# Performance work log

Measured on AMD Instinct MI355X. Metric: run time of the kernel, lower is better.

## Reference

```python
"""Hybrid decoder trunk: DEPTH layers, each a parallel-branch token-mixing sub-layer followed by a squared-ReLU MLP.

Token-mixing sub-layer (Griffin-style parallel merge):
  h = RMSNorm(x)
  [C, B, a, u, v, gA, gB] = split(h @ W_in)
  branch A (short gated conv, LFM2/Hymba style):  yA = B * causal_depthwise_conv3(C * a)
  branch B (chunked gMLP spatial gating):          yB = gelu(u) * (W_s[head] @ LN(gelu(v)) + b)   within 128-position chunks,
                                                   W_s masked lower-triangular (causal)
  merged = sigmoid(gA) * yA + sigmoid(gB) * yB
  x = x + merged @ W_out
Channel mixer: x = x + relu(RMSNorm(x) @ W1)^2 @ W2
Final RMSNorm.

Input  x: (BATCH, SEQ, D_MODEL) float32
Output  : (BATCH, SEQ, D_MODEL)
"""
import jax, jax.numpy as jnp
from jax import lax

D_MODEL = 1024
BATCH = 8
SEQ = 4096
DEPTH = 4

CONV_WIDTH = 3
CONV_DIM = D_MODEL
SGU_DIM = D_MODEL
SGU_HEADS = 8
SGU_HEAD_DIM = SGU_DIM // SGU_HEADS
CHUNK = 128
N_BRANCHES = 2
D_FF = 4 * D_MODEL
IN_COLS = 3 * CONV_DIM + 2 * SGU_DIM + N_BRANCHES * D_MODEL
EPS = 1e-6


SPLIT_POINTS = [
    CONV_DIM,
    2 * CONV_DIM,
    3 * CONV_DIM,
    3 * CONV_DIM + SGU_DIM,
    3 * CONV_DIM + 2 * SGU_DIM,
    3 * CONV_DIM + 2 * SGU_DIM + D_MODEL,
]


def rms_norm(x, g):
    xf = x.astype(jnp.float32)
    y = xf * lax.rsqrt(jnp.mean(xf * xf, axis=-1, keepdims=True) + EPS)
    return (y * g.astype(jnp.float32)).astype(x.dtype)


def layer_norm(x, g, b):
    xf = x.astype(jnp.float32)
    mu = jnp.mean(xf, axis=-1, keepdims=True)
    xc = xf - mu
    var = jnp.mean(xc * xc, axis=-1, keepdims=True)
    y = xc * lax.rsqrt(var + EPS) * g.astype(jnp.float32) + b.astype(jnp.float32)
    return y.astype(x.dtype)


def causal_depthwise_conv(z, w):
    """z: (B, S, C); w: (CONV_WIDTH, C). y[t] = sum_k w[k] * z[t - (CONV_WIDTH-1) + k]."""
    seq = z.shape[1]
    zp = jnp.pad(z, ((0, 0), (CONV_WIDTH - 1, 0), (0, 0)))
    y = w[0] * zp[:, 0:seq]
    for k in range(1, CONV_WIDTH):
        y = y + w[k] * zp[:, k:k + seq]
    return y


def chunked_spatial_gating(u, v, w_s, b_s, ln_g, ln_b):
    """u, v: (B, S, SGU_DIM); w_s: (H, CHUNK, CHUNK); b_s: (H, CHUNK).
    Within each chunk of CHUNK positions: out[t] = u[t] * (sum_{s<=t} W_s[t, s] vn[s] + b[t])."""
    bsz, seq, _ = v.shape
    n_chunks = seq // CHUNK
    vn = layer_norm(v, ln_g, ln_b).reshape(bsz, n_chunks, CHUNK, SGU_HEADS, SGU_HEAD_DIM)
    causal_mask = jnp.tril(jnp.ones((CHUNK, CHUNK), dtype=w_s.dtype))
    mixed = jnp.einsum('hts,bnshd->bnthd', w_s * causal_mask, vn)
    mixed = mixed + jnp.transpose(b_s)[None, None, :, :, None]
    return u * mixed.reshape(bsz, seq, SGU_DIM)


def setup_inputs(seed: int = 0) -> dict:
    key = jax.random.key(seed)
    ks = jax.random.split(key, 14)
    f32 = jnp.float32
    x = jax.random.normal(ks[0], (BATCH, SEQ, D_MODEL), f32)
    norm_mix = 1.0 + 0.02 * jax.random.normal(ks[1], (DEPTH, D_MODEL), f32)
    w_in = jax.random.normal(ks[2], (DEPTH, D_MODEL, IN_COLS), f32) * D_MODEL ** -0.5
    conv_w = jax.random.normal(ks[3], (DEPTH, CONV_WIDTH, CONV_DIM), f32) * CONV_WIDTH ** -0.5
    sgu_w = jax.random.normal(ks[4], (DEPTH, SGU_HEADS, CHUNK, CHUNK), f32) * CHUNK ** -0.5
    sgu_b = 1.0 + 0.02 * jax.random.normal(ks[5], (DEPTH, SGU_HEADS, CHUNK), f32)
    sgu_ln_g = 1.0 + 0.02 * jax.random.normal(ks[6], (DEPTH, SGU_DIM), f32)
    sgu_ln_b = 0.02 * jax.random.normal(ks[7], (DEPTH, SGU_DIM), f32)
    w_out = jax.random.normal(ks[8], (DEPTH, D_MODEL, D_MODEL), f32) * D_MODEL ** -0.5
    norm_mlp = 1.0 + 0.02 * jax.random.normal(ks[9], (DEPTH, D_MODEL), f32)
    w_ff1 = jax.random.normal(ks[10], (DEPTH, D_MODEL, D_FF), f32) * D_MODEL ** -0.5
    w_ff2 = jax.random.normal(ks[11], (DEPTH, D_FF, D_MODEL), f32) * D_FF ** -0.5
    final_norm = 1.0 + 0.02 * jax.random.normal(ks[12], (D_MODEL,), f32)
    return {
        "x": x, "norm_mix": norm_mix, "w_in": w_in, "conv_w": conv_w,
        "sgu_w": sgu_w, "sgu_b": sgu_b, "sgu_ln_g": sgu_ln_g, "sgu_ln_b": sgu_ln_b,
        "w_out": w_out, "norm_mlp": norm_mlp, "w_ff1": w_ff1, "w_ff2": w_ff2,
        "final_norm": final_norm,
    }


def reference(x, norm_mix, w_in, conv_w, sgu_w, sgu_b, sgu_ln_g, sgu_ln_b,
              w_out, norm_mlp, w_ff1, w_ff2, final_norm):
    for l in range(DEPTH):
        h = rms_norm(x, norm_mix[l])
        proj = jnp.einsum('bsd,dc->bsc', h, w_in[l])
        c_gate, b_gate, a_in, u, v, g_a, g_b = jnp.split(proj, SPLIT_POINTS, axis=-1)
        y_a = b_gate * causal_depthwise_conv(c_gate * a_in, conv_w[l])
        y_b = chunked_spatial_gating(jax.nn.gelu(u), jax.nn.gelu(v), sgu_w[l], sgu_b[l],
                                     sgu_ln_g[l], sgu_ln_b[l])
        merged = jax.nn.sigmoid(g_a) * y_a + jax.nn.sigmoid(g_b) * y_b
        x = x + jnp.einsum('bsd,de->bse', merged, w_out[l])
        h = rms_norm(x, norm_mlp[l])
        hid = jnp.square(jax.nn.relu(jnp.einsum('bsd,df->bsf', h, w_ff1[l])))
        x = x + jnp.einsum('bsf,fd->bsd', hid, w_ff2[l])
    return rms_norm(x, final_norm)
```

## Files before the change

kernel.hip:

```cpp
#include <hip/hip_runtime.h>
#include <hip/hip_cooperative_groups.h>
#include <cstdio>
#include <cstdint>
namespace cg = cooperative_groups;
namespace pg8 {
#define PG8_LAS __attribute__((address_space(3)))
typedef unsigned short bf16_t;
typedef short bf16x8 __attribute__((ext_vector_type(8)));
typedef float f32x4 __attribute__((ext_vector_type(4)));
typedef unsigned u32x4 __attribute__((ext_vector_type(4)));
constexpr int BM = 256, BK = 64, HALF = 128, HTB = HALF * BK * 2  , STAGE_BYTES = 8 * HTB, NXCD = 8, WGM = 8;

__host__ __device__ __forceinline__ int lds_byte(int r, int c) { const int st = (r >> 4) * 2 + (c >> 5), rr = r & 15, cc = c & 31, ob = rr * 64 + cc * 2; return st * 1024 + (ob ^ (((ob >> 9) & 1) << 5)); }
__host__ __device__ __forceinline__ void stage_rc(int b, int& R, int& C) { const int st = b / 1024, sb = b % 1024, swz = sb ^ (((sb >> 9) & 1) << 5); R = (st >> 1) * 16 + swz / 64; C = (st & 1) * 32 + (swz % 64) / 2; }
__host__ __device__ __forceinline__ int perm32(int rho) { const int n = rho >> 4, i = rho & 15; return 8 * (i >> 2) + 4 * n + (i & 3); }

struct Unit { int pm, pn; };
struct Gemm { const bf16_t* A; const bf16_t* Bt; int M, N, K; };

struct StaticOrder {
    int nM, nN, nwg, G, c;
    __host__ __device__ void init(int M, int N, int G_, int c_) { nM = M / BM; nN = N / BM; nwg = nM * nN; G = G_; c = c_; }
    __host__ __device__ bool next(int i, Unit& u) const {
        const long L = (long)i * G + c; if (L >= nwg) return false;
        int wgid = (int)L; { const int q = nwg / NXCD, r = nwg % NXCD, xcd = wgid % NXCD, off = wgid / NXCD; wgid = (xcd < r ? xcd * (q + 1) : r * (q + 1) + (xcd - r) * q) + off; }
        const int nig = WGM * nN, gid = wgid / nig, fm = gid * WGM, gsz = (nM - fm) < WGM ? (nM - fm) : WGM;
        u.pm = fm + ((wgid % nig) % gsz); u.pn = (wgid % nig) / gsz; return true;
    }
    __device__ __forceinline__ void a_ready(const Unit&) const {}
    __device__ __forceinline__ void done(const Unit&) const {}
};

struct GemmL { const bf16_t* A; const bf16_t* Bt; int M, N, K, lda; };
__device__ __forceinline__ unsigned cvt_pk_bf16(float lo, float hi) { unsigned r; asm volatile("v_cvt_pk_bf16_f32 %0, %1, %2" : "=v"(r) : "v"(lo), "v"(hi)); return r; }
__device__ __forceinline__ float bf_lo(unsigned w) { return __uint_as_float(w << 16); }
__device__ __forceinline__ float bf_hi(unsigned w) { return __uint_as_float(w & 0xffff0000u); }
__device__ __forceinline__ float sigm(float x) { return __builtin_amdgcn_rcpf(1.f + __builtin_amdgcn_exp2f(-1.4426950408889634f * x)); }
__device__ __forceinline__ float gelu_t(float x) { const float u = x * (1.5957691216057308f + 0.0713548162726f * x * x); return x * __builtin_amdgcn_rcpf(1.f + __builtin_amdgcn_exp2f(-1.4426950408889634f * u)); }
__device__ __forceinline__ f32x4 sigm4(f32x4 v) { return (f32x4){sigm(v[0]), sigm(v[1]), sigm(v[2]), sigm(v[3])}; }
__device__ __forceinline__ f32x4 gelu4(f32x4 v) { return (f32x4){gelu_t(v[0]), gelu_t(v[1]), gelu_t(v[2]), gelu_t(v[3])}; }
__device__ __forceinline__ u32x4 pack8(f32x4 a, f32x4 b) { u32x4 w; w.x = cvt_pk_bf16(a[0], a[1]); w.y = cvt_pk_bf16(a[2], a[3]); w.z = cvt_pk_bf16(b[0], b[1]); w.w = cvt_pk_bf16(b[2], b[3]); return w; }
__device__ __forceinline__ float hsum4(f32x4 a) { return (a[0] + a[1]) + (a[2] + a[3]); }
constexpr float EPS = 1e-6f;
constexpr int DM = 1024, PW = 4096;
__device__ __forceinline__ float row_rstd(const float* ssx, int row, int fq) {
    const f32x4 p = *(const f32x4*)(ssx + (size_t)row * 16 + 4 * fq);
    float s = hsum4(p); s += __shfl_xor(s, 16); s += __shfl_xor(s, 32);
    return rsqrtf(s * (1.0f / DM) + EPS);
}
struct EpiIn {
    static constexpr int PERM = 2; static constexpr bool AFTER_DRAIN = false;
    bf16_t* P; const float* ssx; float* lnp;
    __device__ __forceinline__ void operator()(const f32x4 (&acc)[2][2][4][2], const Unit& u, int wr, int wc, int fr, int fq) const {
        const int row0 = u.pm * BM + wr * 64 + fr, type = u.pn >> 3, j = u.pn & 7, cb = wc * 32 + 8 * fq;
#pragma unroll
        for (int ai = 0; ai < 2; ++ai)
#pragma unroll
            for (int m = 0; m < 4; ++m) {
                const int row = row0 + ai * HALF + m * 16; const float rs = row_rstd(ssx, row, fq);
                const f32x4 x0 = acc[ai][0][m][0] * rs, x1 = acc[ai][0][m][1] * rs, y0 = acc[ai][1][m][0] * rs, y1 = acc[ai][1][m][1] * rs;
                bf16_t* rp = P + (size_t)row * PW;
                if (type == 3) {
                    const f32x4 a0 = gelu4(x0), a1 = gelu4(x1), b0 = gelu4(y0), b1 = gelu4(y1);
                    float s = (hsum4(a0) + hsum4(a1)) + (hsum4(b0) + hsum4(b1));
                    float q = (hsum4(a0 * a0) + hsum4(a1 * a1)) + (hsum4(b0 * b0) + hsum4(b1 * b1));
                    s += __shfl_xor(s, 16); s += __shfl_xor(s, 32); q += __shfl_xor(q, 16); q += __shfl_xor(q, 32);
                    *(u32x4*)(rp + 3072 + 256 * j + 2 * cb) = pack8(a0, a1); *(u32x4*)(rp + 3072 + 256 * j + 2 * cb + 8) = pack8(b0, b1);
                    if (fq == 0) { float* lp = lnp + ((size_t)row * 16 + j * 4 + wc) * 2; lp[0] = s; lp[1] = q; }
                } else {
                    f32x4 o0, o1;
                    if (type == 0) { o0 = x0 * y0; o1 = x1 * y1; }
                    else if (type == 1) { o0 = x0 * sigm4(y0); o1 = x1 * sigm4(y1); }
                    else { o0 = gelu4(x0) * sigm4(y0); o1 = gelu4(x1) * sigm4(y1); }
                    *(u32x4*)(rp + type * 1024 + 128 * j + cb) = pack8(o0, o1);
                }
            }
    }
};
struct EpiRes {
    static constexpr int PERM = 2; static constexpr bool AFTER_DRAIN = false;
    bf16_t* X; float* ssx;
    __device__ __forceinline__ void operator()(const f32x4 (&acc)[2][2][4][2], const Unit& u, int wr, int wc, int fr, int fq) const {
        const int row0 = u.pm * BM + wr * 64 + fr, col0 = u.pn * BM + wc * 64 + 16 * fq;
#pragma unroll
        for (int ai = 0; ai < 2; ++ai)
#pragma unroll
            for (int m = 0; m < 4; ++m) {
                const int row = row0 + ai * HALF + m * 16; float q = 0.f;
#pragma unroll
                for (int bj = 0; bj < 2; ++bj) {
                    bf16_t* p = X + (size_t)row * DM + col0 + bj * 8; const u32x4 o = *(const u32x4*)p;
                    const f32x4 v0 = acc[ai][bj][m][0] + (f32x4){bf_lo(o.x), bf_hi(o.x), bf_lo(o.y), bf_hi(o.y)};
                    const f32x4 v1 = acc[ai][bj][m][1] + (f32x4){bf_lo(o.z), bf_hi(o.z), bf_lo(o.w), bf_hi(o.w)};
                    q += hsum4(v0 * v0) + hsum4(v1 * v1);
                    *(u32x4*)p = pack8(v0, v1);
                }
                q += __shfl_xor(q, 16); q += __shfl_xor(q, 32);
                if (fq == 0) ssx[(size_t)row * 16 + u.pn * 4 + wc] = q;
            }
    }
};
struct EpiFF1 {
    static constexpr int PERM = 2; static constexpr bool AFTER_DRAIN = false;
    bf16_t* H; const float* ssx;
    __device__ __forceinline__ void operator()(const f32x4 (&acc)[2][2][4][2], const Unit& u, int wr, int wc, int fr, int fq) const {
        const int row0 = u.pm * BM + wr * 64 + fr, col0 = u.pn * BM + wc * 64 + 16 * fq;
#pragma unroll
        for (int ai = 0; ai < 2; ++ai)
#pragma unroll
            for (int m = 0; m < 4; ++m) {
                const int row = row0 + ai * HALF + m * 16; const float rs = row_rstd(ssx, row, fq);
#pragma unroll
                for (int bj = 0; bj < 2; ++bj) {
                    f32x4 v0 = acc[ai][bj][m][0] * rs, v1 = acc[ai][bj][m][1] * rs;
                    v0 = __builtin_elementwise_max(v0, (f32x4){0.f, 0.f, 0.f, 0.f}); v1 = __builtin_elementwise_max(v1, (f32x4){0.f, 0.f, 0.f, 0.f});
                    *(u32x4*)(H + (size_t)row * 4096 + col0 + bj * 8) = pack8(v0 * v0, v1 * v1);
                }
            }
    }
};
template <class Epi, class Sched, bool ALIGN_EPI = false, bool SP2 = false>
__device__ __forceinline__ void gemm_phase(PG8_LAS unsigned char* lds, const GemmL g, const Sched& S, const Epi& E) {
    int tid_ = threadIdx.x; asm volatile("" : "+v"(tid_));
    const int tid = tid_, wid = __builtin_amdgcn_readfirstlane(tid >> 6), lane = tid & 63, wr = wid >> 2, wc = wid & 3, fr = lane & 15, fq = lane >> 4;
    const int K = g.K, nt = K / BK, lda = g.lda;
    unsigned voffA[2], voffB[2];
#pragma unroll
    for (int i = 0; i < 2; ++i) { int R, C; stage_rc(tid * 16 + i * 8192, R, C); const int Rb = Epi::PERM == 2 ? (64 * (R >> 5) + 16 * ((R >> 2) & 3) + 4 * ((R >> 4) & 1) + (R & 3)) : Epi::PERM ? ((R & ~31) + perm32(R & 31)) : R;
        voffA[i] = (unsigned)(R * lda + C) * 2u; voffB[i] = (unsigned)(Rb * K + C) * 2u; }
    const size_t kstep = (size_t)(BK * 2);
    const size_t hstepA = (size_t)HALF * lda * 2, hstepB = Epi::PERM == 2 ? (size_t)8 * K * 2 : (size_t)HALF * K * 2;
    const size_t tstepA = 2 * hstepA, tstepB = (size_t)BM * K * 2;
    const unsigned ldsw = (unsigned)wid * 1024u;
    const int aoff = lds_byte(wr * 64 + fr, fq * 8), boff = lds_byte(wc * 32 + fr, fq * 8);
#define PG8_SA(b, h) (((b) * 2 + (h)) * HTB)
#define PG8_SB(b, h) ((4 + (b) * 2 + (h)) * HTB)
#define PG8_STAGE(bufoff, gbase, voff) do { _Pragma("unroll") for (int _i = 0; _i < 2; ++_i) \
        __builtin_amdgcn_global_load_lds((const unsigned*)((const char*)(gbase) + (voff)[_i]), (PG8_LAS unsigned*)(lds + (bufoff) + ldsw + _i * 8192), 16, 0, 0); } while (0)
#define PG8_LDA(dst, b, h) do { _Pragma("unroll") for (int m = 0; m < 4; ++m) _Pragma("unroll") for (int k = 0; k < 2; ++k) dst[m][k] = *(const PG8_LAS bf16x8*)(lds + PG8_SA(b, h) + aoff + m * 2048 + k * 1024); } while (0)
#define PG8_LDB(dst, b, h) do { _Pragma("unroll") for (int n = 0; n < 2; ++n) _Pragma("unroll") for (int k = 0; k < 2; ++k) dst[n][k] = *(const PG8_LAS bf16x8*)(lds + PG8_SB(b, h) + boff + n * 2048 + k * 1024); } while (0)
#define PG8_MMA(ai, bj, At, Bt) do { __builtin_amdgcn_s_setprio(1); _Pragma("unroll") for (int m = 0; m < 4; ++m) _Pragma("unroll") for (int n = 0; n < 2; ++n) _Pragma("unroll") for (int k = 0; k < 2; ++k) \
        acc[ai][bj][m][n] = __builtin_amdgcn_mfma_f32_16x16x32_bf16(Bt[n][k], At[m][k], acc[ai][bj][m][n], 0, 0, 0); __builtin_amdgcn_s_setprio(0); } while (0)
#define PG8_WAIT_V(n) asm volatile("s_waitcnt vmcnt(" #n ")" ::: "memory")
#define PG8_WAIT_L(n) asm volatile("s_waitcnt lgkmcnt(" #n ")" ::: "memory")
#define PG8_BAR __builtin_amdgcn_s_barrier()
#define PG8_SCHED __builtin_amdgcn_sched_barrier(0)
    Unit cur, nxt; int ui = 0;
    if (!S.next(0, cur)) return;
    f32x4 acc[2][2][4][2];
#pragma unroll
    for (int a = 0; a < 2; ++a)
#pragma unroll
        for (int b = 0; b < 2; ++b)
#pragma unroll
            for (int m = 0; m < 4; ++m)
#pragma unroll
                for (int n = 0; n < 2; ++n) acc[a][b][m][n] = (f32x4){0.f, 0.f, 0.f, 0.f};
    bf16x8 At[4][2], B0[2][2], B1[2][2];
    const char* cA = (const char*)g.A + (size_t)cur.pm * tstepA; const char* cB = (const char*)g.Bt + (size_t)cur.pn * tstepB;
    S.a_ready(cur);
    if constexpr (SP2) {
        PG8_STAGE(PG8_SB(0, 0), cB, voffB); PG8_STAGE(PG8_SB(0, 1), cB + hstepB, voffB); PG8_STAGE(PG8_SA(0, 0), cA, voffA); PG8_STAGE(PG8_SA(0, 1), cA + hstepA, voffA);
        if (wr == 1) PG8_BAR;
        PG8_WAIT_V(2); PG8_BAR;
        PG8_STAGE(PG8_SB(1, 0), cB + kstep, voffB); PG8_STAGE(PG8_SA(1, 0), cA + kstep, voffA); PG8_STAGE(PG8_SB(1, 1), cB + hstepB + kstep, voffB);
        PG8_WAIT_V(6); PG8_BAR;
    } else {
        PG8_STAGE(PG8_SB(0, 0), cB, voffB); PG8_STAGE(PG8_SA(0, 0), cA, voffA); PG8_STAGE(PG8_SB(0, 1), cB + hstepB, voffB); PG8_STAGE(PG8_SA(0, 1), cA + hstepA, voffA);
        if (wr == 1) PG8_BAR;
        PG8_WAIT_V(4); PG8_BAR;
        PG8_STAGE(PG8_SB(1, 0), cB + kstep, voffB); PG8_STAGE(PG8_SA(1, 0), cA + kstep, voffA); PG8_STAGE(PG8_SB(1, 1), cB + hstepB + kstep, voffB);
        PG8_WAIT_V(6); PG8_BAR;
    }
    for (;;) {
        const bool has_next = S.next(ui + 1, nxt);
        const char* nA = has_next ? (const char*)g.A + (size_t)nxt.pm * tstepA : cA; const char* nB = has_next ? (const char*)g.Bt + (size_t)nxt.pn * tstepB : cB;
        for (int t = 0; t < nt; t += 2) {
            const bool last = (t == nt - 2);
            const char* a1 = cA + (size_t)(t + 1) * kstep;
            const char* a2 = last ? nA : cA + (size_t)(t + 2) * kstep; const char* b2 = last ? nB : cB + (size_t)(t + 2) * kstep;
            const char* a3 = a2 + kstep; const char* b3 = b2 + kstep;
            if (last && has_next) S.a_ready(nxt);
            if constexpr (SP2) {
            PG8_LDB(B0, 0, 0); PG8_LDB(B1, 0, 1); PG8_SCHED; PG8_LDA(At, 0, 0); PG8_STAGE(PG8_SA(1, 1), a1 + hstepA, voffA);
            PG8_WAIT_V(8); PG8_WAIT_L(0); PG8_BAR; PG8_MMA(0, 0, At, B0); PG8_MMA(0, 1, At, B1); PG8_BAR; PG8_SCHED;
            PG8_LDA(At, 0, 1); PG8_STAGE(PG8_SB(0, 0), b2, voffB); PG8_STAGE(PG8_SB(0, 1), b2 + hstepB, voffB); PG8_STAGE(PG8_SA(0, 0), a2, voffA);
            PG8_WAIT_V(8); PG8_WAIT_L(0); PG8_BAR; PG8_MMA(1, 0, At, B0); PG8_MMA(1, 1, At, B1); PG8_BAR; PG8_SCHED;
            PG8_LDB(B0, 1, 0); PG8_LDB(B1, 1, 1); PG8_SCHED; PG8_LDA(At, 1, 0); PG8_STAGE(PG8_SA(0, 1), a2 + hstepA, voffA);
            PG8_WAIT_V(8); PG8_WAIT_L(0); PG8_BAR; PG8_MMA(0, 0, At, B0); PG8_MMA(0, 1, At, B1); PG8_BAR; PG8_SCHED;
            PG8_LDA(At, 1, 1); PG8_STAGE(PG8_SB(1, 0), b3, voffB); PG8_STAGE(PG8_SB(1, 1), b3 + hstepB, voffB); PG8_STAGE(PG8_SA(1, 0), a3, voffA);
            PG8_WAIT_V(8); PG8_WAIT_L(0); PG8_BAR; PG8_MMA(1, 0, At, B0); PG8_MMA(1, 1, At, B1); PG8_BAR; PG8_SCHED;
            } else {
            PG8_LDB(B0, 0, 0); PG8_SCHED; PG8_LDA(At, 0, 0); PG8_STAGE(PG8_SA(1, 1), a1 + hstepA, voffA);
            PG8_WAIT_L(8); PG8_BAR; PG8_WAIT_L(0); PG8_MMA(0, 0, At, B0); PG8_BAR; PG8_SCHED;
            PG8_LDB(B1, 0, 1); PG8_STAGE(PG8_SB(0, 0), b2, voffB);
            PG8_BAR; PG8_WAIT_L(0); PG8_MMA(0, 1, At, B1); PG8_BAR;
            PG8_LDA(At, 0, 1); PG8_STAGE(PG8_SA(0, 0), a2, voffA);
            PG8_BAR; PG8_WAIT_L(0); PG8_MMA(1, 0, At, B0); PG8_BAR; PG8_SCHED;
            PG8_STAGE(PG8_SB(0, 1), b2 + hstepB, voffB);
            PG8_WAIT_V(6); PG8_BAR; PG8_MMA(1, 1, At, B1); PG8_BAR;
            PG8_LDB(B0, 1, 0); PG8_SCHED; PG8_LDA(At, 1, 0); PG8_STAGE(PG8_SA(0, 1), a2 + hstepA, voffA);
            PG8_WAIT_L(8); PG8_BAR; PG8_WAIT_L(0); PG8_MMA(0, 0, At, B0); PG8_BAR; PG8_SCHED;
            PG8_LDB(B1, 1, 1); PG8_STAGE(PG8_SB(1, 0), b3, voffB);
            PG8_BAR; PG8_WAIT_L(0); PG8_MMA(0, 1, At, B1); PG8_BAR;
            PG8_LDA(At, 1, 1); PG8_STAGE(PG8_SA(1, 0), a3, voffA);
            PG8_BAR; PG8_WAIT_L(0); PG8_MMA(1, 0, At, B0); PG8_BAR; PG8_SCHED;
            PG8_STAGE(PG8_SB(1, 1), b3 + hstepB, voffB);
            PG8_WAIT_V(6); PG8_BAR; PG8_MMA(1, 1, At, B1); PG8_BAR;
            }
        }
        if constexpr (ALIGN_EPI) { if (wr == 0) PG8_BAR; }
        if constexpr (!Epi::AFTER_DRAIN) { E(acc, cur, wr, wc, fr, fq); S.done(cur); }
        if (!has_next) break;
#pragma unroll
        for (int a = 0; a < 2; ++a)
#pragma unroll
            for (int b = 0; b < 2; ++b)
#pragma unroll
                for (int m = 0; m < 4; ++m)
#pragma unroll
                    for (int n = 0; n < 2; ++n) acc[a][b][m][n] = (f32x4){0.f, 0.f, 0.f, 0.f};
        cur = nxt; cA = nA; cB = nB; ++ui;
        if constexpr (ALIGN_EPI) { if (wr == 1) PG8_BAR; }
    }
    PG8_WAIT_V(0);
    if constexpr (!ALIGN_EPI) { if (wr == 0) PG8_BAR; }
    PG8_BAR;
    if constexpr (Epi::AFTER_DRAIN) { E.fused(acc, cur, wr, wc, fr, fq, lds, wid, lane); S.done(cur); }
#undef PG8_SA
#undef PG8_SB
#undef PG8_STAGE
#undef PG8_LDA
#undef PG8_LDB
#undef PG8_MMA
#undef PG8_WAIT_V
#undef PG8_WAIT_L
#undef PG8_BAR
#undef PG8_SCHED
}
}
using pg8::bf16_t; using pg8::bf16x8; using pg8::f32x4; using pg8::u32x4;
#define LAS __attribute__((address_space(3)))
typedef float f32x2 __attribute__((ext_vector_type(2)));
typedef unsigned u32x2 __attribute__((ext_vector_type(2)));
#define LDS_WAIT() asm volatile("s_waitcnt lgkmcnt(0)" ::: "memory")

constexpr int BATCH = 8, SEQ = 4096, D = 1024, NIN = 7168, FF = 4096, DEPTH = 4, CHUNK = 128, NH = 8;
constexpr int M = BATCH * SEQ;
constexpr int NWAVES = 8, NTHR = 512;
constexpr size_t MiB = 1u << 20;
constexpr size_t WS_WIN = 0;
constexpr size_t WS_WOUT = 56 * MiB;
constexpr size_t WS_W1 = 64 * MiB;
constexpr size_t WS_W2 = 96 * MiB;
constexpr size_t WS_SGU = 128 * MiB;
constexpr size_t WS_SSX = 129 * MiB;
constexpr size_t WS_LNP = 131 * MiB;
constexpr size_t WS_XB = 136 * MiB;
constexpr size_t WS_P = 200 * MiB;
constexpr size_t WS_CTL = 456 * MiB, CTL_BYTES = 65536;
constexpr size_t WS_END = 457 * MiB;
constexpr int LDS_XB = 139264;
constexpr int LDS_BYTES = 140288;

__device__ __forceinline__ float wave_sum(float v) {
#pragma unroll
    for (int o = 1; o < 64; o <<= 1) v += __shfl_xor(v, o);
    return v;
}
__device__ __forceinline__ int inv_map_in(int src) {
    const int sec = src >> 10, ch = src & 1023;
    if (sec == 4) return 6144 + ch;
    const int type = (sec == 0 || sec == 2) ? 0 : (sec == 1 || sec == 5) ? 1 : 2, half = (sec == 2 || sec == 5 || sec == 6) ? 1 : 0;
    const int j = ch >> 7, r = ch & 127;
    return type * 2048 + 256 * j + 16 * (r >> 3) + 8 * half + (r & 7);
}
template <bool MAP> __device__ __forceinline__ void transpose_item(const float* W, int N, int n0src, const float* gk, bf16_t* WT, int K, int n0dst, int k0, LAS float* scr, int lane) {
#pragma unroll
    for (int i = 0; i < 32; ++i) { const int kk = 2 * i + (lane >> 5); float v = W[(size_t)(k0 + kk) * N + n0src + (lane & 31)]; if (gk) v *= gk[k0 + kk]; scr[kk * 33 + (lane & 31)] = v; }
    LDS_WAIT(); asm volatile("" ::: "memory");
    const int c = lane & 7;
#pragma unroll
    for (int jj = 0; jj < 4; ++jj) { const int n = (lane >> 3) + 8 * jj; const LAS float* s = scr + (8 * c) * 33 + n;
        u32x4 o; o.x = pg8::cvt_pk_bf16(s[0 * 33], s[1 * 33]); o.y = pg8::cvt_pk_bf16(s[2 * 33], s[3 * 33]); o.z = pg8::cvt_pk_bf16(s[4 * 33], s[5 * 33]); o.w = pg8::cvt_pk_bf16(s[6 * 33], s[7 * 33]);
        *(u32x4*)(WT + (size_t)(MAP ? inv_map_in(n0src + n) : n0dst + n) * K + k0 + 8 * c) = o; }
    LDS_WAIT(); asm volatile("" ::: "memory");
}

struct Args { const float* in[13]; float* out; unsigned char* ws; };

__device__ __forceinline__ void p0_prologue(const Args& a, LAS unsigned char* lds) {
    const int tid = threadIdx.x, lane = tid & 63, wave = __builtin_amdgcn_readfirstlane(tid >> 6);
    const int gw = blockIdx.x * NWAVES + wave, NGW = gridDim.x * NWAVES;
    LAS float* scr = (LAS float*)(lds + wave * 16384);
    const float* norm_mix = a.in[1]; const float* w_in = a.in[2]; const float* w_out = a.in[8]; const float* norm_mlp = a.in[9]; const float* w_ff1 = a.in[10]; const float* w_ff2 = a.in[11];
    bf16_t* WIN = (bf16_t*)(a.ws + WS_WIN); bf16_t* WOUT = (bf16_t*)(a.ws + WS_WOUT); bf16_t* W1 = (bf16_t*)(a.ws + WS_W1); bf16_t* W2 = (bf16_t*)(a.ws + WS_W2);
    constexpr int I_IN = 16 * (NIN / 32), I_OUT = 16 * (D / 32), I_1 = 16 * (FF / 32), I_2 = (FF / 64) * (D / 32), I_L = I_IN + I_OUT + I_1 + I_2;
    for (int it = gw; it < DEPTH * I_L; it += NGW) {
        const int l = it / I_L; int r = it % I_L;
        if (r < I_IN) { const int kb = r / (NIN / 32), nb = r % (NIN / 32); transpose_item<true>(w_in + (size_t)l * D * NIN, NIN, 32 * nb, norm_mix + l * D, WIN + (size_t)l * NIN * D, D, 32 * nb, 64 * kb, scr, lane); continue; } r -= I_IN;
        if (r < I_OUT) { const int kb = r / (D / 32), nb = r % (D / 32); transpose_item<false>(w_out + (size_t)l * D * D, D, 32 * nb, nullptr, WOUT + (size_t)l * D * D, D, 32 * nb, 64 * kb, scr, lane); continue; } r -= I_OUT;
        if (r < I_1) { const int kb = r / (FF / 32), nb = r % (FF / 32); transpose_item<false>(w_ff1 + (size_t)l * D * FF, FF, 32 * nb, norm_mlp + l * D, W1 + (size_t)l * FF * D, D, 32 * nb, 64 * kb, scr, lane); continue; } r -= I_1;
        { const int kb = r / (D / 32), nb = r % (D / 32); transpose_item<false>(w_ff2 + (size_t)l * FF * D, D, 32 * nb, nullptr, W2 + (size_t)l * D * FF, FF, 32 * nb, 64 * kb, scr, lane); }
    }
    const float* x = a.in[0]; bf16_t* XB = (bf16_t*)(a.ws + WS_XB); float* ssx = (float*)(a.ws + WS_SSX);
    for (int m = gw; m < M; m += NGW) {
        const f32x4* xr = (const f32x4*)(x + (size_t)m * D) + lane; float s = 0.f; f32x4 v[4];
#pragma unroll
        for (int j = 0; j < 4; ++j) { v[j] = xr[64 * j]; s += pg8::hsum4(v[j] * v[j]); }
        s = wave_sum(s);
        u32x2* o = (u32x2*)(XB + (size_t)m * D) + lane;
#pragma unroll
        for (int j = 0; j < 4; ++j) { u32x2 w; w.x = pg8::cvt_pk_bf16(v[j][0], v[j][1]); w.y = pg8::cvt_pk_bf16(v[j][2], v[j][3]); o[64 * j] = w; }
        if (lane < 16) ssx[(size_t)m * 16 + lane] = lane == 0 ? s : 0.f;
    }
    const float* sw = a.in[4]; bf16_t* SG = (bf16_t*)(a.ws + WS_SGU);
    for (int e = blockIdx.x * NTHR + tid; e < DEPTH * NH * CHUNK * CHUNK / 4; e += gridDim.x * NTHR) {
        const f32x4 v = *((const f32x4*)sw + e); const int s0 = (e * 4) & 127, t = ((e * 4) >> 7) & 127;
        u32x2 w; w.x = pg8::cvt_pk_bf16(s0 <= t ? v[0] : 0.f, s0 + 1 <= t ? v[1] : 0.f); w.y = pg8::cvt_pk_bf16(s0 + 2 <= t ? v[2] : 0.f, s0 + 3 <= t ? v[3] : 0.f);
        *((u32x2*)SG + e) = w;
    }
}

constexpr int VN_STRIDE = 272;
constexpr int MX_STRIDE = 132;
constexpr int LDS_VN = 0, LDS_MX = 128 * VN_STRIDE, LDS_ST = LDS_MX + 128 * MX_STRIDE * 4;
constexpr int LDS_WS = LDS_ST + 1024;
static_assert(LDS_WS + 128 * VN_STRIDE <= LDS_XB, "mixer LDS map");
#define MIX_BAR() do { asm volatile("s_waitcnt lgkmcnt(0)" ::: "memory"); __builtin_amdgcn_s_barrier(); asm volatile("" ::: "memory"); } while (0)
#define UNP0(r) ((f32x4){pg8::bf_lo(r.x), pg8::bf_hi(r.x), pg8::bf_lo(r.y), pg8::bf_hi(r.y)})
#define UNP1(r) ((f32x4){pg8::bf_lo(r.z), pg8::bf_hi(r.z), pg8::bf_lo(r.w), pg8::bf_hi(r.w)})
__device__ __forceinline__ void mixer_phase(LAS unsigned char* lds, bf16_t* P, const float* lnp, const float* lng, const float* lnb, const bf16_t* Wsb, const float* bs, const float* cw) {
    int tid_ = threadIdx.x; asm volatile("" : "+v"(tid_));
    const int tid = tid_, lane = tid & 63, w = __builtin_amdgcn_readfirstlane(tid >> 6), fr = lane & 15, fq = lane >> 4;
    const int dc = tid & 15, sr = tid >> 4;
    const int h = blockIdx.x & 7, bh = blockIdx.x >> 3, nbh = ((int)gridDim.x - h + 7) >> 3, d0 = h * 128 + 8 * dc;
    const int NCH = M / CHUNK;
    LAS f32x2* ST = (LAS f32x2*)(lds + LDS_ST);
    float bsv[8];
#pragma unroll
    for (int i = 0; i < 8; ++i) bsv[i] = bs[h * 128 + 16 * i + fr];
#pragma unroll
    for (int j = 0; j < 4; ++j) { const int t = sr + 32 * j; *(LAS u32x4*)(lds + LDS_WS + t * VN_STRIDE + dc * 16) = *(const u32x4*)(Wsb + (size_t)(h * 128 + t) * 128 + 8 * dc); }
    const f32x4 g0 = *(const f32x4*)(lng + d0), g1 = *(const f32x4*)(lng + d0 + 4), b0 = *(const f32x4*)(lnb + d0), b1 = *(const f32x4*)(lnb + d0 + 4);
    f32x4 w0[2], w1[2], w2[2];
#pragma unroll
    for (int k = 0; k < 2; ++k) { w0[k] = *(const f32x4*)(cw + d0 + 4 * k); w1[k] = *(const f32x4*)(cw + 1024 + d0 + 4 * k); w2[k] = *(const f32x4*)(cw + 2048 + d0 + 4 * k); }
    u32x4 nraw[4]; f32x4 nst[2];
    int cn = bh;
    if (cn < NCH) {
#pragma unroll
        for (int j = 0; j < 4; ++j) nraw[j] = *(const u32x4*)(P + (size_t)(cn * CHUNK + sr + 32 * j) * pg8::PW + 3072 + d0);
        const f32x4* p = (const f32x4*)(lnp + (size_t)(cn * CHUNK + (tid >> 2)) * 32 + 8 * (tid & 3)); nst[0] = p[0]; nst[1] = p[1];
    }
    for (; cn < NCH; cn += nbh) {
        const int row0 = cn * CHUNK;
        u32x4 pc0[4], pc1[4], pc2[4], pbg[4], pug[4];
        const u32x4 zero = (u32x4){0u, 0u, 0u, 0u};
#pragma unroll
        for (int j = 0; j < 4; ++j) {
            const int t = sr + 32 * j, pos = (cn & 31) * CHUNK + t; const bf16_t* rp = P + (size_t)(row0 + t) * pg8::PW + d0;
            pc0[j] = *(const u32x4*)rp; pc1[j] = pos >= 1 ? *(const u32x4*)(rp - pg8::PW) : zero; pc2[j] = pos >= 2 ? *(const u32x4*)(rp - 2 * pg8::PW) : zero;
            pbg[j] = *(const u32x4*)(rp + 1024); pug[j] = *(const u32x4*)(rp + 2048);
        }
        {
            float s = (nst[0][0] + nst[0][2]) + (nst[1][0] + nst[1][2]), q = (nst[0][1] + nst[0][3]) + (nst[1][1] + nst[1][3]);
            s += __shfl_xor(s, 1); s += __shfl_xor(s, 2); q += __shfl_xor(q, 1); q += __shfl_xor(q, 2);
            const float mean = s * (1.0f / D), var = fmaxf(q * (1.0f / D) - mean * mean, 0.f);
            if ((tid & 3) == 0) ST[tid >> 2] = (f32x2){mean, rsqrtf(var + pg8::EPS)};
        }
        MIX_BAR();
#pragma unroll
        for (int j = 0; j < 4; ++j) {
            const int s = sr + 32 * j; const f32x2 st = ST[s];
            const f32x4 v0 = (UNP0(nraw[j]) - st.x) * st.y * g0 + b0, v1 = (UNP1(nraw[j]) - st.x) * st.y * g1 + b1;
            *(LAS u32x4*)(lds + LDS_VN + s * VN_STRIDE + dc * 16) = pg8::pack8(v0, v1);
        }
        MIX_BAR();
        {
            bf16x8 av[4];
#pragma unroll
            for (int kk = 0; kk < 4; ++kk)
#pragma unroll
                for (int e = 0; e < 8; ++e) av[kk][e] = *(const LAS short*)(lds + LDS_VN + (32 * kk + 8 * fq + e) * VN_STRIDE + (16 * w + fr) * 2);
#pragma unroll
            for (int i = 0; i < 8; ++i) {
                f32x4 acc = (f32x4){0.f, 0.f, 0.f, 0.f};
#pragma unroll
                for (int kk = 0; kk < 4; ++kk) if (kk <= i / 2) acc = __builtin_amdgcn_mfma_f32_16x16x32_bf16(av[kk], *(const LAS bf16x8*)(lds + LDS_WS + (16 * i + fr) * VN_STRIDE + (32 * kk + 8 * fq) * 2), acc, 0, 0, 0);
                acc = acc + bsv[i];
                *(LAS f32x4*)(lds + LDS_MX + ((16 * i + fr) * MX_STRIDE + 16 * w + 4 * fq) * 4) = acc;
            }
        }
        MIX_BAR();
        if (cn + nbh < NCH) {
            const int nr0 = (cn + nbh) * CHUNK;
#pragma unroll
            for (int j = 0; j < 4; ++j) nraw[j] = *(const u32x4*)(P + (size_t)(nr0 + sr + 32 * j) * pg8::PW + 3072 + d0);
            const f32x4* p = (const f32x4*)(lnp + (size_t)(nr0 + (tid >> 2)) * 32 + 8 * (tid & 3)); nst[0] = p[0]; nst[1] = p[1];
        }
#pragma unroll
        for (int j = 0; j < 4; ++j) {
            const int t = sr + 32 * j; bf16_t* rp = P + (size_t)(row0 + t) * pg8::PW + d0;
            const LAS f32x4* mx = (const LAS f32x4*)(lds + LDS_MX + (t * MX_STRIDE + 8 * dc) * 4);
            const f32x4 m0 = mx[0], m1 = mx[1];
            const f32x4 o0 = UNP0(pbg[j]) * (w0[0] * UNP0(pc2[j]) + w1[0] * UNP0(pc1[j]) + w2[0] * UNP0(pc0[j])) + UNP0(pug[j]) * m0;
            const f32x4 o1 = UNP1(pbg[j]) * (w0[1] * UNP1(pc2[j]) + w1[1] * UNP1(pc1[j]) + w2[1] * UNP1(pc0[j])) + UNP1(pug[j]) * m1;
            *(u32x4*)(rp + 1024) = pg8::pack8(o0, o1);
        }
    }
    asm volatile("s_waitcnt vmcnt(0) lgkmcnt(0)" ::: "memory"); __builtin_amdgcn_s_barrier(); asm volatile("" ::: "memory");
}
#undef UNP0
#undef UNP1

__device__ __forceinline__ void final_phase(const bf16_t* XB, const float* fn, float* out) {
    const int tid = threadIdx.x, lane = tid & 63, wave = tid >> 6; const int gw = blockIdx.x * NWAVES + wave, NGW = gridDim.x * NWAVES;
    f32x4 g[2][2];
#pragma unroll
    for (int j = 0; j < 2; ++j) { g[j][0] = *(const f32x4*)(fn + 8 * lane + 512 * j); g[j][1] = *(const f32x4*)(fn + 8 * lane + 512 * j + 4); }
    for (int m = gw; m < M; m += NGW) {
        f32x4 v[2][2]; float s = 0.f;
#pragma unroll
        for (int j = 0; j < 2; ++j) { const u32x4 r = *(const u32x4*)(XB + (size_t)m * D + 8 * lane + 512 * j);
            v[j][0] = (f32x4){pg8::bf_lo(r.x), pg8::bf_hi(r.x), pg8::bf_lo(r.y), pg8::bf_hi(r.y)}; v[j][1] = (f32x4){pg8::bf_lo(r.z), pg8::bf_hi(r.z), pg8::bf_lo(r.w), pg8::bf_hi(r.w)};
            s += pg8::hsum4(v[j][0] * v[j][0]) + pg8::hsum4(v[j][1] * v[j][1]); }
        const float rs = rsqrtf(wave_sum(s) * (1.0f / D) + pg8::EPS);
#pragma unroll
        for (int j = 0; j < 2; ++j) { f32x4* o = (f32x4*)(out + (size_t)m * D + 8 * lane + 512 * j); o[0] = v[j][0] * rs * g[j][0]; o[1] = v[j][1] * rs * g[j][1]; }
    }
}

#define XB_TMO      128
#define XB_XCNT(j)  (256  + 64 * (j))
#define XB_XSUB(j)  (1280 + 64 * (j))
#define XB_XGEN(j)  (2304 + 64 * (j))
#define XB_TOP      3328
#define XB_TOPGEN   3392
#define XCD_BAR_WORDS 3456
#define XB_SPIN_CAP (1u << 18)

__device__ __forceinline__ unsigned xb_ld(unsigned* p)              { return __hip_atomic_load(p, __ATOMIC_RELAXED, __HIP_MEMORY_SCOPE_AGENT); }
__device__ __forceinline__ unsigned xb_add(unsigned* p, unsigned v) { return __hip_atomic_fetch_add(p, v, __ATOMIC_RELAXED, __HIP_MEMORY_SCOPE_AGENT); }
__device__ __forceinline__ unsigned xb_xcc_id() { return (unsigned)__builtin_amdgcn_s_getreg((3 << 11) | 20) & 0xFu; }
#define XB_SPIN(cond, bar) do { unsigned _sp = 0; while (cond) { __builtin_amdgcn_s_sleep(1); \
    if ((++_sp & 255u) == 0u) { if (xb_ld(&(bar)[XB_TMO])) break; if (_sp > XB_SPIN_CAP) { atomicAdd(&(bar)[XB_TMO], 1u); break; } } } } while (0)

struct XcdBarrier {
    unsigned* bar; unsigned x;
    volatile LAS unsigned* st;
};

__device__ __forceinline__ XcdBarrier xcd_barrier_post(unsigned* bar, volatile LAS unsigned* st) {
    XcdBarrier b; b.bar = bar; b.x = xb_xcc_id(); b.st = st;
    if (threadIdx.x == 0) (void)xb_add(&bar[XB_XCNT(b.x)], 1u);
    return b;
}
__device__ __forceinline__ void xcd_barrier_complete(unsigned* bar, unsigned x, unsigned& nloc, unsigned& nx) {
    const unsigned G = gridDim.x * gridDim.y * gridDim.z;
    unsigned sum, cnt, mine, sp = 0u;
    for (;;) {
        sum = 0u; cnt = 0u; mine = 0u;
#pragma unroll
        for (unsigned j = 0; j < 16; ++j) { const unsigned c = xb_ld(&bar[XB_XCNT(j)]); sum += c; cnt += (c > 0u) ? 1u : 0u; mine = (j == x) ? c : mine; }
        if (sum == G) break;
        __builtin_amdgcn_s_sleep(1);
        if ((++sp & 255u) == 0u) { if (xb_ld(&bar[XB_TMO])) break; if (sp > XB_SPIN_CAP) { atomicAdd(&bar[XB_TMO], 1u); break; } }
    }
    nloc = mine > 0u ? mine : 1u; nx = cnt > 0u ? cnt : 1u;
}

__device__ __forceinline__ void xcd_barrier(const XcdBarrier& b) {
    asm volatile("s_waitcnt vmcnt(0)" ::: "memory");
    __syncthreads();
    if (threadIdx.x == 0) {
        unsigned* bar = b.bar;
        __builtin_amdgcn_s_waitcnt(0);
        unsigned nloc = b.st[0], nx = b.st[1];
        if (nloc == 0u) { xcd_barrier_complete(bar, b.x, nloc, nx); b.st[0] = nloc; b.st[1] = nx; }
        const unsigned old = xb_add(&bar[XB_XSUB(b.x)], 1u);
        const unsigned gen = old / nloc;
        if (old + 1u == (gen + 1u) * nloc) {
            __builtin_amdgcn_fence(__ATOMIC_RELEASE, "agent");
            asm volatile("s_waitcnt vmcnt(0)" ::: "memory");
            const unsigned og = xb_add(&bar[XB_TOP], 1u);
            const unsigned tg = og / nx;
            if (og + 1u == (tg + 1u) * nx) xb_add(&bar[XB_TOPGEN], 1u);
            else XB_SPIN(xb_ld(&bar[XB_TOPGEN]) == tg, bar);
            __builtin_amdgcn_fence(__ATOMIC_ACQUIRE, "agent");
            xb_add(&bar[XB_XGEN(b.x)], 1u);
            asm volatile("s_waitcnt vmcnt(0)" ::: "memory");
        } else {
            XB_SPIN(xb_ld(&bar[XB_XGEN(b.x)]) == gen, bar);
            __builtin_amdgcn_fence(__ATOMIC_ACQUIRE, "agent");
            asm volatile("s_waitcnt vmcnt(0)" ::: "memory");
        }
    }
    __syncthreads();
}

__global__ void __launch_bounds__(NTHR, 2) fwd_megakernel(Args a) {
    extern __shared__ __attribute__((aligned(16))) unsigned char lds_raw[];
    LAS unsigned char* lds = (LAS unsigned char*)lds_raw;
    cg::grid_group grid = cg::this_grid();
    unsigned char* ws = a.ws;
    bf16_t* XB = (bf16_t*)(ws + WS_XB); bf16_t* P = (bf16_t*)(ws + WS_P); float* ssx = (float*)(ws + WS_SSX); float* lnp = (float*)(ws + WS_LNP);
    const int G = gridDim.x, c = blockIdx.x;
    if (threadIdx.x < 2) ((LAS unsigned*)(lds + LDS_XB))[threadIdx.x] = 0u;
    __syncthreads();
    const XcdBarrier bar = xcd_barrier_post((unsigned*)(ws + WS_CTL), (volatile LAS unsigned*)(lds + LDS_XB));

    p0_prologue(a, lds);
    grid.sync();
#pragma unroll 1
    for (int l = 0; l < DEPTH; ++l) {
        {
            pg8::GemmL g{XB, (const bf16_t*)(ws + WS_WIN) + (size_t)l * NIN * D, M, NIN, D, D}; pg8::StaticOrder S; S.init(M, NIN, G, c);
            pg8::EpiIn E{P, ssx, lnp};
            pg8::gemm_phase<pg8::EpiIn, pg8::StaticOrder, true, true>(lds, g, S, E);
        }
        xcd_barrier(bar);
        mixer_phase(lds, P, lnp, a.in[6] + l * D, a.in[7] + l * D, (const bf16_t*)(ws + WS_SGU) + (size_t)l * NH * CHUNK * CHUNK, a.in[5] + l * NH * CHUNK, a.in[3] + l * 3 * D);
        xcd_barrier(bar);
        {
            pg8::GemmL g{P + 1024, (const bf16_t*)(ws + WS_WOUT) + (size_t)l * D * D, M, D, D, pg8::PW}; pg8::StaticOrder S; S.init(M, D, G, c);
            pg8::EpiRes E{XB, ssx};
            pg8::gemm_phase<pg8::EpiRes, pg8::StaticOrder, true, true>(lds, g, S, E);
        }
        xcd_barrier(bar);
        {
            pg8::GemmL g{XB, (const bf16_t*)(ws + WS_W1) + (size_t)l * FF * D, M, FF, D, D}; pg8::StaticOrder S; S.init(M, FF, G, c);
            pg8::EpiFF1 E{P, ssx};
            pg8::gemm_phase<pg8::EpiFF1, pg8::StaticOrder, true, true>(lds, g, S, E);
        }
        xcd_barrier(bar);
        {
            pg8::GemmL g{P, (const bf16_t*)(ws + WS_W2) + (size_t)l * D * FF, M, D, FF, FF}; pg8::StaticOrder S; S.init(M, D, G, c);
            pg8::EpiRes E{XB, ssx};
            pg8::gemm_phase<pg8::EpiRes, pg8::StaticOrder, true, true>(lds, g, S, E);
        }
        xcd_barrier(bar);
    }
    final_phase(XB, a.in[12], a.out);
}

extern "C" void kernel_launch(void* const* d_in, const int* in_sizes, int n_in, void* d_out, int out_size, void* d_ws, size_t ws_size, hipStream_t stream) {
    static int grid = 0;
    if (grid == 0) {
        if (n_in != 13 || ws_size < WS_END) { fprintf(stderr, "kernel_launch: unexpected inputs (n_in %d, ws %zu)\n", n_in, ws_size); grid = -1; return; }
        int dev = 0, cus = 0, per_cu = 0;
        hipGetDevice(&dev); hipDeviceGetAttribute(&cus, hipDeviceAttributeMultiprocessorCount, dev);
        hipFuncSetAttribute((const void*)fwd_megakernel, hipFuncAttributeMaxDynamicSharedMemorySize, LDS_BYTES);
        if (hipOccupancyMaxActiveBlocksPerMultiprocessor(&per_cu, (const void*)fwd_megakernel, NTHR, LDS_BYTES) != hipSuccess || per_cu < 1) { fprintf(stderr, "kernel_launch: occupancy query says %d\n", per_cu); per_cu = 1; }
        (void)hipGetLastError();
        grid = cus * per_cu;
    }
    if (grid < 0) return;
    Args a{};
    for (int i = 0; i < 13; ++i) a.in[i] = (const float*)d_in[i];
    a.out = (float*)d_out; a.ws = (unsigned char*)d_ws;
    if (hipMemsetAsync((char*)d_ws + WS_CTL, 0, CTL_BYTES, stream) != hipSuccess) { fprintf(stderr, "memset failed\n"); return; }
    void* args[] = {&a};
    hipError_t e = hipLaunchCooperativeKernel((const void*)fwd_megakernel, dim3(grid), dim3(NTHR), args, LDS_BYTES, stream);
    if (e != hipSuccess) fprintf(stderr, "cooperative launch failed: %s (grid %d)\n", hipGetErrorString(e), grid);
}
```

Baseline: 4.968 ms.

## Partition rows per XCD so layers sync with XCD-local barriers only

New measurement: 4.689 ms. 5.6% less time.

```diff
diff --git a/kernel.hip b/kernel.hip
--- a/kernel.hip
+++ b/kernel.hip
@@ -31,6 +31,17 @@
     __device__ __forceinline__ void done(const Unit&) const {}
 };
 
+struct XcdOrder {
+    int nN, nloc, rank, xi, nx, per;
+    __host__ __device__ void init(int N, int nloc_, int rank_, int xi_, int nx_) { nN = N / BM; nloc = nloc_; rank = rank_; xi = xi_; nx = nx_; per = 16 * nN; }
+    __host__ __device__ bool next(int i, Unit& u) const {
+        const int L = i * nloc + rank, k = L / per, b = xi + k * nx; if (b >= 8) return false;
+        const int w = L % per, nig = 4 * nN, gid = w / nig, ww = w % nig;
+        u.pm = b * 16 + gid * 4 + (ww & 3); u.pn = ww >> 2; return true;
+    }
+    __device__ __forceinline__ void a_ready(const Unit&) const {}
+    __device__ __forceinline__ void done(const Unit&) const {}
+};
 struct GemmL { const bf16_t* A; const bf16_t* Bt; int M, N, K, lda; };
 __device__ __forceinline__ unsigned cvt_pk_bf16(float lo, float hi) { unsigned r; asm volatile("v_cvt_pk_bf16_f32 %0, %1, %2" : "=v"(r) : "v"(lo), "v"(hi)); return r; }
 __device__ __forceinline__ float bf_lo(unsigned w) { return __uint_as_float(w << 16); }
@@ -43,38 +54,75 @@
 __device__ __forceinline__ float hsum4(f32x4 a) { return (a[0] + a[1]) + (a[2] + a[3]); }
 constexpr float EPS = 1e-6f;
 constexpr int DM = 1024, PW = 4096;
-__device__ __forceinline__ float row_rstd(const float* ssx, int row, int fq) {
-    const f32x4 p = *(const f32x4*)(ssx + (size_t)row * 16 + 4 * fq);
-    float s = hsum4(p); s += __shfl_xor(s, 16); s += __shfl_xor(s, 32);
-    return rsqrtf(s * (1.0f / DM) + EPS);
+__device__ __forceinline__ void rows_rstd(float (&rs)[2][4], const float* ssx, int row0, int fq) {
+    f32x4 p[2][4];
+#pragma unroll
+    for (int ai = 0; ai < 2; ++ai)
+#pragma unroll
+        for (int m = 0; m < 4; ++m) p[ai][m] = *(const f32x4*)(ssx + (size_t)(row0 + ai * HALF + m * 16) * 16 + 4 * fq);
+#pragma unroll
+    for (int ai = 0; ai < 2; ++ai)
+#pragma unroll
+        for (int m = 0; m < 4; ++m) rs[ai][m] = hsum4(p[ai][m]);
+#pragma unroll
+    for (int ai = 0; ai < 2; ++ai)
+#pragma unroll
+        for (int m = 0; m < 4; ++m) rs[ai][m] += __shfl_xor(rs[ai][m], 16);
+#pragma unroll
+    for (int ai = 0; ai < 2; ++ai)
+#pragma unroll
+        for (int m = 0; m < 4; ++m) rs[ai][m] += __shfl_xor(rs[ai][m], 32);
+#pragma unroll
+    for (int ai = 0; ai < 2; ++ai)
+#pragma unroll
+        for (int m = 0; m < 4; ++m) rs[ai][m] = rsqrtf(rs[ai][m] * (1.0f / DM) + EPS);
 }
 struct EpiIn {
     static constexpr int PERM = 2; static constexpr bool AFTER_DRAIN = false;
     bf16_t* P; const float* ssx; float* lnp;
     __device__ __forceinline__ void operator()(const f32x4 (&acc)[2][2][4][2], const Unit& u, int wr, int wc, int fr, int fq) const {
         const int row0 = u.pm * BM + wr * 64 + fr, type = u.pn >> 3, j = u.pn & 7, cb = wc * 32 + 8 * fq;
-#pragma unroll
-        for (int ai = 0; ai < 2; ++ai)
-#pragma unroll
-            for (int m = 0; m < 4; ++m) {
-                const int row = row0 + ai * HALF + m * 16; const float rs = row_rstd(ssx, row, fq);
-                const f32x4 x0 = acc[ai][0][m][0] * rs, x1 = acc[ai][0][m][1] * rs, y0 = acc[ai][1][m][0] * rs, y1 = acc[ai][1][m][1] * rs;
-                bf16_t* rp = P + (size_t)row * PW;
-                if (type == 3) {
-                    const f32x4 a0 = gelu4(x0), a1 = gelu4(x1), b0 = gelu4(y0), b1 = gelu4(y1);
-                    float s = (hsum4(a0) + hsum4(a1)) + (hsum4(b0) + hsum4(b1));
-                    float q = (hsum4(a0 * a0) + hsum4(a1 * a1)) + (hsum4(b0 * b0) + hsum4(b1 * b1));
-                    s += __shfl_xor(s, 16); s += __shfl_xor(s, 32); q += __shfl_xor(q, 16); q += __shfl_xor(q, 32);
+        float rs[2][4]; rows_rstd(rs, ssx, row0, fq);
+        if (type == 3) {
+            float sv[2][4], qv[2][4];
+#pragma unroll
+            for (int ai = 0; ai < 2; ++ai)
+#pragma unroll
+                for (int m = 0; m < 4; ++m) {
+                    const float r = rs[ai][m]; bf16_t* rp = P + (size_t)(row0 + ai * HALF + m * 16) * PW;
+                    const f32x4 a0 = gelu4(acc[ai][0][m][0] * r), a1 = gelu4(acc[ai][0][m][1] * r), b0 = gelu4(acc[ai][1][m][0] * r), b1 = gelu4(acc[ai][1][m][1] * r);
+                    sv[ai][m] = (hsum4(a0) + hsum4(a1)) + (hsum4(b0) + hsum4(b1));
+                    qv[ai][m] = (hsum4(a0 * a0) + hsum4(a1 * a1)) + (hsum4(b0 * b0) + hsum4(b1 * b1));
                     *(u32x4*)(rp + 3072 + 256 * j + 2 * cb) = pack8(a0, a1); *(u32x4*)(rp + 3072 + 256 * j + 2 * cb + 8) = pack8(b0, b1);
-                    if (fq == 0) { float* lp = lnp + ((size_t)row * 16 + j * 4 + wc) * 2; lp[0] = s; lp[1] = q; }
-                } else {
+                }
+#pragma unroll
+            for (int ai = 0; ai < 2; ++ai)
+#pragma unroll
+                for (int m = 0; m < 4; ++m) { sv[ai][m] += __shfl_xor(sv[ai][m], 16); qv[ai][m] += __shfl_xor(qv[ai][m], 16); }
+#pragma unroll
+            for (int ai = 0; ai < 2; ++ai)
+#pragma unroll
+                for (int m = 0; m < 4; ++m) { sv[ai][m] += __shfl_xor(sv[ai][m], 32); qv[ai][m] += __shfl_xor(qv[ai][m], 32); }
+            if (fq == 0) {
+#pragma unroll
+                for (int ai = 0; ai < 2; ++ai)
+#pragma unroll
+                    for (int m = 0; m < 4; ++m) { float* lp = lnp + ((size_t)(row0 + ai * HALF + m * 16) * 16 + j * 4 + wc) * 2; lp[0] = sv[ai][m]; lp[1] = qv[ai][m]; }
+            }
+        } else {
+#pragma unroll
+            for (int ai = 0; ai < 2; ++ai)
+#pragma unroll
+                for (int m = 0; m < 4; ++m) {
+                    const float r = rs[ai][m]; bf16_t* rp = P + (size_t)(row0 + ai * HALF + m * 16) * PW;
+                    const f32x4 x0 = acc[ai][0][m][0] * r, x1 = acc[ai][0][m][1] * r, y0 = acc[ai][1][m][0] * r, y1 = acc[ai][1][m][1] * r;
                     f32x4 o0, o1;
                     if (type == 0) { o0 = x0 * y0; o1 = x1 * y1; }
                     else if (type == 1) { o0 = x0 * sigm4(y0); o1 = x1 * sigm4(y1); }
                     else { o0 = gelu4(x0) * sigm4(y0); o1 = gelu4(x1) * sigm4(y1); }
                     *(u32x4*)(rp + type * 1024 + 128 * j + cb) = pack8(o0, o1);
                 }
-            }
+        }
     }
 };
 struct EpiRes {
@@ -82,22 +130,38 @@
     bf16_t* X; float* ssx;
     __device__ __forceinline__ void operator()(const f32x4 (&acc)[2][2][4][2], const Unit& u, int wr, int wc, int fr, int fq) const {
         const int row0 = u.pm * BM + wr * 64 + fr, col0 = u.pn * BM + wc * 64 + 16 * fq;
+        float qv[2][4];
+        bf16_t* p = X + (size_t)row0 * DM + col0;
+        u32x4 c0 = *(const u32x4*)p, c1 = *(const u32x4*)(p + 8);
+#pragma unroll
+        for (int g = 0; g < 8; ++g) {
+            const int ai = g >> 2, m = g & 3;
+            bf16_t* pn_ = X + (size_t)(row0 + ((g + 1) >> 2) * HALF + ((g + 1) & 3) * 16) * DM + col0;
+            u32x4 n0 = c0, n1 = c1;
+            if (g < 7) { n0 = *(const u32x4*)pn_; n1 = *(const u32x4*)(pn_ + 8); }
+            __builtin_amdgcn_sched_barrier(0);
+            const f32x4 v0 = acc[ai][0][m][0] + (f32x4){bf_lo(c0.x), bf_hi(c0.x), bf_lo(c0.y), bf_hi(c0.y)};
+            const f32x4 v1 = acc[ai][0][m][1] + (f32x4){bf_lo(c0.z), bf_hi(c0.z), bf_lo(c0.w), bf_hi(c0.w)};
+            const f32x4 v2 = acc[ai][1][m][0] + (f32x4){bf_lo(c1.x), bf_hi(c1.x), bf_lo(c1.y), bf_hi(c1.y)};
+            const f32x4 v3 = acc[ai][1][m][1] + (f32x4){bf_lo(c1.z), bf_hi(c1.z), bf_lo(c1.w), bf_hi(c1.w)};
+            qv[ai][m] = (hsum4(v0 * v0) + hsum4(v1 * v1)) + (hsum4(v2 * v2) + hsum4(v3 * v3));
+            *(u32x4*)p = pack8(v0, v1); *(u32x4*)(p + 8) = pack8(v2, v3);
+            p = pn_; c0 = n0; c1 = n1;
+        }
 #pragma unroll
         for (int ai = 0; ai < 2; ++ai)
 #pragma unroll
-            for (int m = 0; m < 4; ++m) {
-                const int row = row0 + ai * HALF + m * 16; float q = 0.f;
-#pragma unroll
-                for (int bj = 0; bj < 2; ++bj) {
-                    bf16_t* p = X + (size_t)row * DM + col0 + bj * 8; const u32x4 o = *(const u32x4*)p;
-                    const f32x4 v0 = acc[ai][bj][m][0] + (f32x4){bf_lo(o.x), bf_hi(o.x), bf_lo(o.y), bf_hi(o.y)};
-                    const f32x4 v1 = acc[ai][bj][m][1] + (f32x4){bf_lo(o.z), bf_hi(o.z), bf_lo(o.w), bf_hi(o.w)};
-                    q += hsum4(v0 * v0) + hsum4(v1 * v1);
-                    *(u32x4*)p = pack8(v0, v1);
-                }
-                q += __shfl_xor(q, 16); q += __shfl_xor(q, 32);
-                if (fq == 0) ssx[(size_t)row * 16 + u.pn * 4 + wc] = q;
-            }
+            for (int m = 0; m < 4; ++m) qv[ai][m] += __shfl_xor(qv[ai][m], 16);
+#pragma unroll
+        for (int ai = 0; ai < 2; ++ai)
+#pragma unroll
+            for (int m = 0; m < 4; ++m) qv[ai][m] += __shfl_xor(qv[ai][m], 32);
+        if (fq == 0) {
+#pragma unroll
+            for (int ai = 0; ai < 2; ++ai)
+#pragma unroll
+                for (int m = 0; m < 4; ++m) ssx[(size_t)(row0 + ai * HALF + m * 16) * 16 + u.pn * 4 + wc] = qv[ai][m];
+        }
     }
 };
 struct EpiFF1 {
@@ -105,16 +169,17 @@
     bf16_t* H; const float* ssx;
     __device__ __forceinline__ void operator()(const f32x4 (&acc)[2][2][4][2], const Unit& u, int wr, int wc, int fr, int fq) const {
         const int row0 = u.pm * BM + wr * 64 + fr, col0 = u.pn * BM + wc * 64 + 16 * fq;
+        float rs[2][4]; rows_rstd(rs, ssx, row0, fq);
 #pragma unroll
         for (int ai = 0; ai < 2; ++ai)
 #pragma unroll
             for (int m = 0; m < 4; ++m) {
-                const int row = row0 + ai * HALF + m * 16; const float rs = row_rstd(ssx, row, fq);
+                const float r = rs[ai][m]; bf16_t* hp = H + (size_t)(row0 + ai * HALF + m * 16) * 4096 + col0;
 #pragma unroll
                 for (int bj = 0; bj < 2; ++bj) {
-                    f32x4 v0 = acc[ai][bj][m][0] * rs, v1 = acc[ai][bj][m][1] * rs;
+                    f32x4 v0 = acc[ai][bj][m][0] * r, v1 = acc[ai][bj][m][1] * r;
                     v0 = __builtin_elementwise_max(v0, (f32x4){0.f, 0.f, 0.f, 0.f}); v1 = __builtin_elementwise_max(v1, (f32x4){0.f, 0.f, 0.f, 0.f});
-                    *(u32x4*)(H + (size_t)row * 4096 + col0 + bj * 8) = pack8(v0 * v0, v1 * v1);
+                    *(u32x4*)(hp + bj * 8) = pack8(v0 * v0, v1 * v1);
                 }
             }
     }
@@ -260,8 +325,8 @@
 constexpr size_t WS_P = 200 * MiB;
 constexpr size_t WS_CTL = 456 * MiB, CTL_BYTES = 65536;
 constexpr size_t WS_END = 457 * MiB;
-constexpr int LDS_XB = 139264;
-constexpr int LDS_BYTES = 140288;
+constexpr int LDS_XB = 141312;
+constexpr int LDS_BYTES = 142336;
 
 __device__ __forceinline__ float wave_sum(float v) {
 #pragma unroll
@@ -275,14 +340,16 @@
     const int j = ch >> 7, r = ch & 127;
     return type * 2048 + 256 * j + 16 * (r >> 3) + 8 * half + (r & 7);
 }
-template <bool MAP> __device__ __forceinline__ void transpose_item(const float* W, int N, int n0src, const float* gk, bf16_t* WT, int K, int n0dst, int k0, LAS float* scr, int lane) {
-#pragma unroll
-    for (int i = 0; i < 32; ++i) { const int kk = 2 * i + (lane >> 5); float v = W[(size_t)(k0 + kk) * N + n0src + (lane & 31)]; if (gk) v *= gk[k0 + kk]; scr[kk * 33 + (lane & 31)] = v; }
+template <bool MAP, bool SCALE> __device__ __forceinline__ void transpose_item(const float* W, int N, int n0src, const float* gk, bf16_t* WT, int K, int n0dst, int k0, LAS float* scr, int lane) {
+#pragma unroll
+    for (int i = 0; i < 32; ++i) { const int kk = 2 * i + (lane >> 5); scr[kk * 33 + (lane & 31)] = W[(size_t)(k0 + kk) * N + n0src + (lane & 31)]; }
     LDS_WAIT(); asm volatile("" ::: "memory");
     const int c = lane & 7;
+    f32x4 ga = (f32x4){1.f, 1.f, 1.f, 1.f}, gb = ga;
+    if (SCALE) { ga = *(const f32x4*)(gk + k0 + 8 * c); gb = *(const f32x4*)(gk + k0 + 8 * c + 4); }
 #pragma unroll
     for (int jj = 0; jj < 4; ++jj) { const int n = (lane >> 3) + 8 * jj; const LAS float* s = scr + (8 * c) * 33 + n;
-        u32x4 o; o.x = pg8::cvt_pk_bf16(s[0 * 33], s[1 * 33]); o.y = pg8::cvt_pk_bf16(s[2 * 33], s[3 * 33]); o.z = pg8::cvt_pk_bf16(s[4 * 33], s[5 * 33]); o.w = pg8::cvt_pk_bf16(s[6 * 33], s[7 * 33]);
+        u32x4 o; o.x = pg8::cvt_pk_bf16(s[0 * 33] * ga[0], s[1 * 33] * ga[1]); o.y = pg8::cvt_pk_bf16(s[2 * 33] * ga[2], s[3 * 33] * ga[3]); o.z = pg8::cvt_pk_bf16(s[4 * 33] * gb[0], s[5 * 33] * gb[1]); o.w = pg8::cvt_pk_bf16(s[6 * 33] * gb[2], s[7 * 33] * gb[3]);
         *(u32x4*)(WT + (size_t)(MAP ? inv_map_in(n0src + n) : n0dst + n) * K + k0 + 8 * c) = o; }
     LDS_WAIT(); asm volatile("" ::: "memory");
 }
@@ -298,10 +365,10 @@
     constexpr int I_IN = 16 * (NIN / 32), I_OUT = 16 * (D / 32), I_1 = 16 * (FF / 32), I_2 = (FF / 64) * (D / 32), I_L = I_IN + I_OUT + I_1 + I_2;
     for (int it = gw; it < DEPTH * I_L; it += NGW) {
         const int l = it / I_L; int r = it % I_L;
-        if (r < I_IN) { const int kb = r / (NIN / 32), nb = r % (NIN / 32); transpose_item<true>(w_in + (size_t)l * D * NIN, NIN, 32 * nb, norm_mix + l * D, WIN + (size_t)l * NIN * D, D, 32 * nb, 64 * kb, scr, lane); continue; } r -= I_IN;
-        if (r < I_OUT) { const int kb = r / (D / 32), nb = r % (D / 32); transpose_item<false>(w_out + (size_t)l * D * D, D, 32 * nb, nullptr, WOUT + (size_t)l * D * D, D, 32 * nb, 64 * kb, scr, lane); continue; } r -= I_OUT;
-        if (r < I_1) { const int kb = r / (FF / 32), nb = r % (FF / 32); transpose_item<false>(w_ff1 + (size_t)l * D * FF, FF, 32 * nb, norm_mlp + l * D, W1 + (size_t)l * FF * D, D, 32 * nb, 64 * kb, scr, lane); continue; } r -= I_1;
-        { const int kb = r / (D / 32), nb = r % (D / 32); transpose_item<false>(w_ff2 + (size_t)l * FF * D, D, 32 * nb, nullptr, W2 + (size_t)l * D * FF, FF, 32 * nb, 64 * kb, scr, lane); }
+        if (r < I_IN) { const int kb = r / (NIN / 32), nb = r % (NIN / 32); transpose_item<true, true>(w_in + (size_t)l * D * NIN, NIN, 32 * nb, norm_mix + l * D, WIN + (size_t)l * NIN * D, D, 32 * nb, 64 * kb, scr, lane); continue; } r -= I_IN;
+        if (r < I_OUT) { const int kb = r / (D / 32), nb = r % (D / 32); transpose_item<false, false>(w_out + (size_t)l * D * D, D, 32 * nb, nullptr, WOUT + (size_t)l * D * D, D, 32 * nb, 64 * kb, scr, lane); continue; } r -= I_OUT;
+        if (r < I_1) { const int kb = r / (FF / 32), nb = r % (FF / 32); transpose_item<false, true>(w_ff1 + (size_t)l * D * FF, FF, 32 * nb, norm_mlp + l * D, W1 + (size_t)l * FF * D, D, 32 * nb, 64 * kb, scr, lane); continue; } r -= I_1;
+        { const int kb = r / (D / 32), nb = r % (D / 32); transpose_item<false, false>(w_ff2 + (size_t)l * FF * D, D, 32 * nb, nullptr, W2 + (size_t)l * D * FF, FF, 32 * nb, 64 * kb, scr, lane); }
     }
     const float* x = a.in[0]; bf16_t* XB = (bf16_t*)(a.ws + WS_XB); float* ssx = (float*)(a.ws + WS_SSX);
     for (int m = gw; m < M; m += NGW) {
@@ -326,41 +393,51 @@
 constexpr int MX_STRIDE = 132;
 constexpr int LDS_VN = 0, LDS_MX = 128 * VN_STRIDE, LDS_ST = LDS_MX + 128 * MX_STRIDE * 4;
 constexpr int LDS_WS = LDS_ST + 1024;
-static_assert(LDS_WS + 128 * VN_STRIDE <= LDS_XB, "mixer LDS map");
+constexpr int LDS_CT = LDS_WS + 128 * VN_STRIDE;
+static_assert(LDS_CT + 16 * 160 <= LDS_XB, "mixer LDS map");
 #define MIX_BAR() do { asm volatile("s_waitcnt lgkmcnt(0)" ::: "memory"); __builtin_amdgcn_s_barrier(); asm volatile("" ::: "memory"); } while (0)
 #define UNP0(r) ((f32x4){pg8::bf_lo(r.x), pg8::bf_hi(r.x), pg8::bf_lo(r.y), pg8::bf_hi(r.y)})
 #define UNP1(r) ((f32x4){pg8::bf_lo(r.z), pg8::bf_hi(r.z), pg8::bf_lo(r.w), pg8::bf_hi(r.w)})
-__device__ __forceinline__ void mixer_phase(LAS unsigned char* lds, bf16_t* P, const float* lnp, const float* lng, const float* lnb, const bf16_t* Wsb, const float* bs, const float* cw) {
+__device__ __forceinline__ void mixer_phase(LAS unsigned char* lds, bf16_t* P, const float* lnp, const float* lng, const float* lnb, const bf16_t* Wsb, const float* bs, const float* cw, int rank, int nloc, int xi, int nx) {
     int tid_ = threadIdx.x; asm volatile("" : "+v"(tid_));
     const int tid = tid_, lane = tid & 63, w = __builtin_amdgcn_readfirstlane(tid >> 6), fr = lane & 15, fq = lane >> 4;
     const int dc = tid & 15, sr = tid >> 4;
-    const int h = blockIdx.x & 7, bh = blockIdx.x >> 3, nbh = ((int)gridDim.x - h + 7) >> 3, d0 = h * 128 + 8 * dc;
-    const int NCH = M / CHUNK;
     LAS f32x2* ST = (LAS f32x2*)(lds + LDS_ST);
+    const LAS f32x4* CT = (const LAS f32x4*)(lds + LDS_CT + dc * 160);
+#define MIX_DECODE(i_, valid_, h_, cn_) do { const int U_ = (i_) * nloc + rank, b_ = xi + (U_ >> 8) * nx; valid_ = b_ < 8; h_ = U_ & 7; cn_ = b_ * 32 + ((U_ & 255) >> 3); } while (0)
     float bsv[8];
-#pragma unroll
-    for (int i = 0; i < 8; ++i) bsv[i] = bs[h * 128 + 16 * i + fr];
-#pragma unroll
-    for (int j = 0; j < 4; ++j) { const int t = sr + 32 * j; *(LAS u32x4*)(lds + LDS_WS + t * VN_STRIDE + dc * 16) = *(const u32x4*)(Wsb + (size_t)(h * 128 + t) * 128 + 8 * dc); }
-    const f32x4 g0 = *(const f32x4*)(lng + d0), g1 = *(const f32x4*)(lng + d0 + 4), b0 = *(const f32x4*)(lnb + d0), b1 = *(const f32x4*)(lnb + d0 + 4);
-    f32x4 w0[2], w1[2], w2[2];
-#pragma unroll
-    for (int k = 0; k < 2; ++k) { w0[k] = *(const f32x4*)(cw + d0 + 4 * k); w1[k] = *(const f32x4*)(cw + 1024 + d0 + 4 * k); w2[k] = *(const f32x4*)(cw + 2048 + d0 + 4 * k); }
     u32x4 nraw[4]; f32x4 nst[2];
-    int cn = bh;
-    if (cn < NCH) {
-#pragma unroll
-        for (int j = 0; j < 4; ++j) nraw[j] = *(const u32x4*)(P + (size_t)(cn * CHUNK + sr + 32 * j) * pg8::PW + 3072 + d0);
+    int it = 0, cur_h = -1; bool valid; int h, cn;
+    MIX_DECODE(0, valid, h, cn);
+    if (valid) {
+        const int d0n = h * 128 + 8 * dc;
+#pragma unroll
+        for (int j = 0; j < 4; ++j) nraw[j] = *(const u32x4*)(P + (size_t)(cn * CHUNK + sr + 32 * j) * pg8::PW + 3072 + d0n);
         const f32x4* p = (const f32x4*)(lnp + (size_t)(cn * CHUNK + (tid >> 2)) * 32 + 8 * (tid & 3)); nst[0] = p[0]; nst[1] = p[1];
     }
-    for (; cn < NCH; cn += nbh) {
-        const int row0 = cn * CHUNK;
+    while (valid) {
+        const int row0 = cn * CHUNK, d0 = h * 128 + 8 * dc;
+        if (h != cur_h) {
+            MIX_BAR();
+#pragma unroll
+            for (int i = 0; i < 8; ++i) bsv[i] = bs[h * 128 + 16 * i + fr];
+            u32x4 wt[4];
+#pragma unroll
+            for (int j = 0; j < 4; ++j) wt[j] = *(const u32x4*)(Wsb + (size_t)(h * 128 + sr + 32 * j) * 128 + 8 * dc);
+#pragma unroll
+            for (int j = 0; j < 4; ++j) *(LAS u32x4*)(lds + LDS_WS + (sr + 32 * j) * VN_STRIDE + dc * 16) = wt[j];
+            if (tid < 160) {
+                const int tdc = tid / 10, k = tid % 10, td0 = h * 128 + 8 * tdc + 4 * (k & 1);
+                const float* src = k < 2 ? lng + td0 : k < 4 ? lnb + td0 : cw + (k / 2 - 2) * 1024 + td0;
+                *(LAS f32x4*)(lds + LDS_CT + tdc * 160 + k * 16) = *(const f32x4*)src;
+            }
+            cur_h = h;
+        }
         u32x4 pc0[4], pc1[4], pc2[4], pbg[4], pug[4];
-        const u32x4 zero = (u32x4){0u, 0u, 0u, 0u};
 #pragma unroll
         for (int j = 0; j < 4; ++j) {
             const int t = sr + 32 * j, pos = (cn & 31) * CHUNK + t; const bf16_t* rp = P + (size_t)(row0 + t) * pg8::PW + d0;
-            pc0[j] = *(const u32x4*)rp; pc1[j] = pos >= 1 ? *(const u32x4*)(rp - pg8::PW) : zero; pc2[j] = pos >= 2 ? *(const u32x4*)(rp - 2 * pg8::PW) : zero;
+            pc0[j] = *(const u32x4*)rp; pc1[j] = *(const u32x4*)(rp - (pos >= 1 ? pg8::PW : 0)); pc2[j] = *(const u32x4*)(rp - (pos >= 2 ? 2 * pg8::PW : 0));
             pbg[j] = *(const u32x4*)(rp + 1024); pug[j] = *(const u32x4*)(rp + 2048);
         }
         {
@@ -370,13 +447,26 @@
             if ((tid & 3) == 0) ST[tid >> 2] = (f32x2){mean, rsqrtf(var + pg8::EPS)};
         }
         MIX_BAR();
-#pragma unroll
-        for (int j = 0; j < 4; ++j) {
-            const int s = sr + 32 * j; const f32x2 st = ST[s];
-            const f32x4 v0 = (UNP0(nraw[j]) - st.x) * st.y * g0 + b0, v1 = (UNP1(nraw[j]) - st.x) * st.y * g1 + b1;
-            *(LAS u32x4*)(lds + LDS_VN + s * VN_STRIDE + dc * 16) = pg8::pack8(v0, v1);
+        {
+            const f32x4 g0 = CT[0], g1 = CT[1], b0 = CT[2], b1 = CT[3];
+            f32x2 st[4];
+#pragma unroll
+            for (int j = 0; j < 4; ++j) st[j] = ST[sr + 32 * j];
+#pragma unroll
+            for (int j = 0; j < 4; ++j) {
+                const f32x4 v0 = (UNP0(nraw[j]) - st[j].x) * st[j].y * g0 + b0, v1 = (UNP1(nraw[j]) - st[j].x) * st[j].y * g1 + b1;
+                *(LAS u32x4*)(lds + LDS_VN + (sr + 32 * j) * VN_STRIDE + dc * 16) = pg8::pack8(v0, v1);
+            }
         }
         MIX_BAR();
+        bool nvalid; int nh, ncn;
+        MIX_DECODE(it + 1, nvalid, nh, ncn);
+        {
+            const int pcn = nvalid ? ncn : cn, ph = nvalid ? nh : h, nr0 = pcn * CHUNK, d0n = ph * 128 + 8 * dc;
+#pragma unroll
+            for (int j = 0; j < 4; ++j) nraw[j] = *(const u32x4*)(P + (size_t)(nr0 + sr + 32 * j) * pg8::PW + 3072 + d0n);
+            const f32x4* p = (const f32x4*)(lnp + (size_t)(nr0 + (tid >> 2)) * 32 + 8 * (tid & 3)); nst[0] = p[0]; nst[1] = p[1];
+        }
         {
             bf16x8 av[4];
 #pragma unroll
@@ -393,108 +483,78 @@
             }
         }
         MIX_BAR();
-        if (cn + nbh < NCH) {
-            const int nr0 = (cn + nbh) * CHUNK;
-#pragma unroll
-            for (int j = 0; j < 4; ++j) nraw[j] = *(const u32x4*)(P + (size_t)(nr0 + sr + 32 * j) * pg8::PW + 3072 + d0);
-            const f32x4* p = (const f32x4*)(lnp + (size_t)(nr0 + (tid >> 2)) * 32 + 8 * (tid & 3)); nst[0] = p[0]; nst[1] = p[1];
-        }
-#pragma unroll
-        for (int j = 0; j < 4; ++j) {
-            const int t = sr + 32 * j; bf16_t* rp = P + (size_t)(row0 + t) * pg8::PW + d0;
-            const LAS f32x4* mx = (const LAS f32x4*)(lds + LDS_MX + (t * MX_STRIDE + 8 * dc) * 4);
-            const f32x4 m0 = mx[0], m1 = mx[1];
-            const f32x4 o0 = UNP0(pbg[j]) * (w0[0] * UNP0(pc2[j]) + w1[0] * UNP0(pc1[j]) + w2[0] * UNP0(pc0[j])) + UNP0(pug[j]) * m0;
-            const f32x4 o1 = UNP1(pbg[j]) * (w0[1] * UNP1(pc2[j]) + w1[1] * UNP1(pc1[j]) + w2[1] * UNP1(pc0[j])) + UNP1(pug[j]) * m1;
-            *(u32x4*)(rp + 1024) = pg8::pack8(o0, o1);
-        }
-    }
+        {
+            const f32x4 w00 = CT[4], w01 = CT[5], w10 = CT[6], w11 = CT[7], w20 = CT[8], w21 = CT[9];
+            const u32x4 zero = (u32x4){0u, 0u, 0u, 0u};
+#pragma unroll
+            for (int j = 0; j < 4; ++j) {
+                const int t = sr + 32 * j, pos = (cn & 31) * CHUNK + t; bf16_t* rp = P + (size_t)(row0 + t) * pg8::PW + d0;
+                const LAS f32x4* mx = (const LAS f32x4*)(lds + LDS_MX + (t * MX_STRIDE + 8 * dc) * 4);
+                const f32x4 m0 = mx[0], m1 = mx[1];
+                const u32x4 c1 = pos >= 1 ? pc1[j] : zero, c2 = pos >= 2 ? pc2[j] : zero;
+                const f32x4 o0 = UNP0(pbg[j]) * (w00 * UNP0(c2) + w10 * UNP0(c1) + w20 * UNP0(pc0[j])) + UNP0(pug[j]) * m0;
+                const f32x4 o1 = UNP1(pbg[j]) * (w01 * UNP1(c2) + w11 * UNP1(c1) + w21 * UNP1(pc0[j])) + UNP1(pug[j]) * m1;
+                *(u32x4*)(rp + 1024) = pg8::pack8(o0, o1);
+            }
+        }
+        ++it; valid = nvalid; h = nh; cn = ncn;
+    }
+#undef MIX_DECODE
     asm volatile("s_waitcnt vmcnt(0) lgkmcnt(0)" ::: "memory"); __builtin_amdgcn_s_barrier(); asm volatile("" ::: "memory");
 }
 #undef UNP0
 #undef UNP1
 
-__device__ __forceinline__ void final_phase(const bf16_t* XB, const float* fn, float* out) {
-    const int tid = threadIdx.x, lane = tid & 63, wave = tid >> 6; const int gw = blockIdx.x * NWAVES + wave, NGW = gridDim.x * NWAVES;
+__device__ __forceinline__ void final_phase(const bf16_t* XB, const float* fn, float* out, int rank, int nloc, int xi, int nx) {
+    const int tid = threadIdx.x, lane = tid & 63, wave = tid >> 6; const int gw = rank * NWAVES + wave, NGW = nloc * NWAVES;
     f32x4 g[2][2];
 #pragma unroll
     for (int j = 0; j < 2; ++j) { g[j][0] = *(const f32x4*)(fn + 8 * lane + 512 * j); g[j][1] = *(const f32x4*)(fn + 8 * lane + 512 * j + 4); }
-    for (int m = gw; m < M; m += NGW) {
-        f32x4 v[2][2]; float s = 0.f;
-#pragma unroll
-        for (int j = 0; j < 2; ++j) { const u32x4 r = *(const u32x4*)(XB + (size_t)m * D + 8 * lane + 512 * j);
-            v[j][0] = (f32x4){pg8::bf_lo(r.x), pg8::bf_hi(r.x), pg8::bf_lo(r.y), pg8::bf_hi(r.y)}; v[j][1] = (f32x4){pg8::bf_lo(r.z), pg8::bf_hi(r.z), pg8::bf_lo(r.w), pg8::bf_hi(r.w)};
-            s += pg8::hsum4(v[j][0] * v[j][0]) + pg8::hsum4(v[j][1] * v[j][1]); }
-        const float rs = rsqrtf(wave_sum(s) * (1.0f / D) + pg8::EPS);
-#pragma unroll
-        for (int j = 0; j < 2; ++j) { f32x4* o = (f32x4*)(out + (size_t)m * D + 8 * lane + 512 * j); o[0] = v[j][0] * rs * g[j][0]; o[1] = v[j][1] * rs * g[j][1]; }
-    }
-}
-
-#define XB_TMO      128
-#define XB_XCNT(j)  (256  + 64 * (j))
-#define XB_XSUB(j)  (1280 + 64 * (j))
-#define XB_XGEN(j)  (2304 + 64 * (j))
-#define XB_TOP      3328
-#define XB_TOPGEN   3392
-#define XCD_BAR_WORDS 3456
-#define XB_SPIN_CAP (1u << 18)
-
+    for (int b = xi; b < BATCH; b += nx)
+    for (int m = b * SEQ + gw; m < (b + 1) * SEQ; m += 4 * NGW) {
+        u32x4 r[4][2]; int mr[4];
+#pragma unroll
+        for (int q = 0; q < 4; ++q) { mr[q] = m + q * NGW < (b + 1) * SEQ ? m + q * NGW : m;
+#pragma unroll
+            for (int j = 0; j < 2; ++j) r[q][j] = *(const u32x4*)(XB + (size_t)mr[q] * D + 8 * lane + 512 * j); }
+#pragma unroll
+        for (int q = 0; q < 4; ++q) {
+            f32x4 v[2][2]; float s = 0.f;
+#pragma unroll
+            for (int j = 0; j < 2; ++j) { v[j][0] = (f32x4){pg8::bf_lo(r[q][j].x), pg8::bf_hi(r[q][j].x), pg8::bf_lo(r[q][j].y), pg8::bf_hi(r[q][j].y)}; v[j][1] = (f32x4){pg8::bf_lo(r[q][j].z), pg8::bf_hi(r[q][j].z), pg8::bf_lo(r[q][j].w), pg8::bf_hi(r[q][j].w)};
+                s += pg8::hsum4(v[j][0] * v[j][0]) + pg8::hsum4(v[j][1] * v[j][1]); }
+            const float rs = rsqrtf(wave_sum(s) * (1.0f / D) + pg8::EPS);
+            if (q == 0 || mr[q] != m) {
+#pragma unroll
+                for (int j = 0; j < 2; ++j) { f32x4* o = (f32x4*)(out + (size_t)mr[q] * D + 8 * lane + 512 * j); o[0] = v[j][0] * rs * g[j][0]; o[1] = v[j][1] * rs * g[j][1]; }
+            }
+        }
+    }
+}
+
+#define XC_CNT(j) (64 * (j))
+#define XC_ARR(j) (1024 + 64 * (j))
+#define XC_GEN(j) (2048 + 64 * (j))
+#define XC_TMO    3072
 __device__ __forceinline__ unsigned xb_ld(unsigned* p)              { return __hip_atomic_load(p, __ATOMIC_RELAXED, __HIP_MEMORY_SCOPE_AGENT); }
 __device__ __forceinline__ unsigned xb_add(unsigned* p, unsigned v) { return __hip_atomic_fetch_add(p, v, __ATOMIC_RELAXED, __HIP_MEMORY_SCOPE_AGENT); }
 __device__ __forceinline__ unsigned xb_xcc_id() { return (unsigned)__builtin_amdgcn_s_getreg((3 << 11) | 20) & 0xFu; }
-#define XB_SPIN(cond, bar) do { unsigned _sp = 0; while (cond) { __builtin_amdgcn_s_sleep(1); \
-    if ((++_sp & 255u) == 0u) { if (xb_ld(&(bar)[XB_TMO])) break; if (_sp > XB_SPIN_CAP) { atomicAdd(&(bar)[XB_TMO], 1u); break; } } } } while (0)
-
-struct XcdBarrier {
-    unsigned* bar; unsigned x;
-    volatile LAS unsigned* st;
-};
-
-__device__ __forceinline__ XcdBarrier xcd_barrier_post(unsigned* bar, volatile LAS unsigned* st) {
-    XcdBarrier b; b.bar = bar; b.x = xb_xcc_id(); b.st = st;
-    if (threadIdx.x == 0) (void)xb_add(&bar[XB_XCNT(b.x)], 1u);
-    return b;
-}
-__device__ __forceinline__ void xcd_barrier_complete(unsigned* bar, unsigned x, unsigned& nloc, unsigned& nx) {
-    const unsigned G = gridDim.x * gridDim.y * gridDim.z;
-    unsigned sum, cnt, mine, sp = 0u;
-    for (;;) {
-        sum = 0u; cnt = 0u; mine = 0u;
-#pragma unroll
-        for (unsigned j = 0; j < 16; ++j) { const unsigned c = xb_ld(&bar[XB_XCNT(j)]); sum += c; cnt += (c > 0u) ? 1u : 0u; mine = (j == x) ? c : mine; }
-        if (sum == G) break;
-        __builtin_amdgcn_s_sleep(1);
-        if ((++sp & 255u) == 0u) { if (xb_ld(&bar[XB_TMO])) break; if (sp > XB_SPIN_CAP) { atomicAdd(&bar[XB_TMO], 1u); break; } }
-    }
-    nloc = mine > 0u ? mine : 1u; nx = cnt > 0u ? cnt : 1u;
-}
-
-__device__ __forceinline__ void xcd_barrier(const XcdBarrier& b) {
+__device__ __forceinline__ void xcd_local_barrier(unsigned* ctl, unsigned x, unsigned nloc) {
     asm volatile("s_waitcnt vmcnt(0)" ::: "memory");
     __syncthreads();
     if (threadIdx.x == 0) {
-        unsigned* bar = b.bar;
         __builtin_amdgcn_s_waitcnt(0);
-        unsigned nloc = b.st[0], nx = b.st[1];
-        if (nloc == 0u) { xcd_barrier_complete(bar, b.x, nloc, nx); b.st[0] = nloc; b.st[1] = nx; }
-        const unsigned old = xb_add(&bar[XB_XSUB(b.x)], 1u);
-        const unsigned gen = old / nloc;
+        const unsigned old = xb_add(&ctl[XC_ARR(x)], 1u), gen = old / nloc;
         if (old + 1u == (gen + 1u) * nloc) {
             __builtin_amdgcn_fence(__ATOMIC_RELEASE, "agent");
             asm volatile("s_waitcnt vmcnt(0)" ::: "memory");
-            const unsigned og = xb_add(&bar[XB_TOP], 1u);
-            const unsigned tg = og / nx;
-            if (og + 1u == (tg + 1u) * nx) xb_add(&bar[XB_TOPGEN], 1u);
-            else XB_SPIN(xb_ld(&bar[XB_TOPGEN]) == tg, bar);
-            __builtin_amdgcn_fence(__ATOMIC_ACQUIRE, "agent");
-            xb_add(&bar[XB_XGEN(b.x)], 1u);
-            asm volatile("s_waitcnt vmcnt(0)" ::: "memory");
+            xb_add(&ctl[XC_GEN(x)], 1u);
         } else {
-            XB_SPIN(xb_ld(&bar[XB_XGEN(b.x)]) == gen, bar);
-            __builtin_amdgcn_fence(__ATOMIC_ACQUIRE, "agent");
-            asm volatile("s_waitcnt vmcnt(0)" ::: "memory");
-        }
+            unsigned sp = 0;
+            while (xb_ld(&ctl[XC_GEN(x)]) == gen) { __builtin_amdgcn_s_sleep(1); if ((++sp & 255u) == 0u) { if (xb_ld(&ctl[XC_TMO])) break; if (sp > (1u << 20)) { atomicAdd(&ctl[XC_TMO], 1u); break; } } }
+        }
+        __builtin_amdgcn_fence(__ATOMIC_ACQUIRE, "agent");
+        asm volatile("s_waitcnt vmcnt(0)" ::: "memory");
     }
     __syncthreads();
 }
@@ -505,43 +565,48 @@
     cg::grid_group grid = cg::this_grid();
     unsigned char* ws = a.ws;
     bf16_t* XB = (bf16_t*)(ws + WS_XB); bf16_t* P = (bf16_t*)(ws + WS_P); float* ssx = (float*)(ws + WS_SSX); float* lnp = (float*)(ws + WS_LNP);
-    const int G = gridDim.x, c = blockIdx.x;
-    if (threadIdx.x < 2) ((LAS unsigned*)(lds + LDS_XB))[threadIdx.x] = 0u;
+    unsigned* ctl = (unsigned*)(ws + WS_CTL);
+    volatile LAS unsigned* LW = (volatile LAS unsigned*)(lds + LDS_XB);
+    if (threadIdx.x == 0) { const unsigned x = xb_xcc_id(); LW[0] = xb_add(&ctl[XC_CNT(x)], 1u); LW[1] = x; }
     __syncthreads();
-    const XcdBarrier bar = xcd_barrier_post((unsigned*)(ws + WS_CTL), (volatile LAS unsigned*)(lds + LDS_XB));
+    const int rank = __builtin_amdgcn_readfirstlane((int)LW[0]), xcc = __builtin_amdgcn_readfirstlane((int)LW[1]);
 
     p0_prologue(a, lds);
     grid.sync();
+    int nloc = 1, xi = 0, nx = 0;
+    const int cl = (threadIdx.x & 63) < 16 ? (int)xb_ld(&ctl[XC_CNT(threadIdx.x & 15)]) : 0;
+#pragma unroll
+    for (int j = 0; j < 16; ++j) { const int cj = __builtin_amdgcn_readlane(cl, j); nx += cj > 0; xi += (cj > 0 && j < xcc); if (j == xcc) nloc = cj; }
 #pragma unroll 1
     for (int l = 0; l < DEPTH; ++l) {
         {
-            pg8::GemmL g{XB, (const bf16_t*)(ws + WS_WIN) + (size_t)l * NIN * D, M, NIN, D, D}; pg8::StaticOrder S; S.init(M, NIN, G, c);
+            pg8::GemmL g{XB, (const bf16_t*)(ws + WS_WIN) + (size_t)l * NIN * D, M, NIN, D, D}; pg8::XcdOrder S; S.init(NIN, nloc, rank, xi, nx);
             pg8::EpiIn E{P, ssx, lnp};
-            pg8::gemm_phase<pg8::EpiIn, pg8::StaticOrder, true, true>(lds, g, S, E);
-        }
-        xcd_barrier(bar);
-        mixer_phase(lds, P, lnp, a.in[6] + l * D, a.in[7] + l * D, (const bf16_t*)(ws + WS_SGU) + (size_t)l * NH * CHUNK * CHUNK, a.in[5] + l * NH * CHUNK, a.in[3] + l * 3 * D);
-        xcd_barrier(bar);
-        {
-            pg8::GemmL g{P + 1024, (const bf16_t*)(ws + WS_WOUT) + (size_t)l * D * D, M, D, D, pg8::PW}; pg8::StaticOrder S; S.init(M, D, G, c);
+            pg8::gemm_phase<pg8::EpiIn, pg8::XcdOrder, true, true>(lds, g, S, E);
+        }
+        xcd_local_barrier(ctl, (unsigned)xcc, (unsigned)nloc);
+        mixer_phase(lds, P, lnp, a.in[6] + l * D, a.in[7] + l * D, (const bf16_t*)(ws + WS_SGU) + (size_t)l * NH * CHUNK * CHUNK, a.in[5] + l * NH * CHUNK, a.in[3] + l * 3 * D, rank, nloc, xi, nx);
+        xcd_local_barrier(ctl, (unsigned)xcc, (unsigned)nloc);
+        {
+            pg8::GemmL g{P + 1024, (const bf16_t*)(ws + WS_WOUT) + (size_t)l * D * D, M, D, D, pg8::PW}; pg8::XcdOrder S; S.init(D, nloc, rank, xi, nx);
             pg8::EpiRes E{XB, ssx};
-            pg8::gemm_phase<pg8::EpiRes, pg8::StaticOrder, true, true>(lds, g, S, E);
-        }
-        xcd_barrier(bar);
-        {
-            pg8::GemmL g{XB, (const bf16_t*)(ws + WS_W1) + (size_t)l * FF * D, M, FF, D, D}; pg8::StaticOrder S; S.init(M, FF, G, c);
+            pg8::gemm_phase<pg8::EpiRes, pg8::XcdOrder, true, true>(lds, g, S, E);
+        }
+        xcd_local_barrier(ctl, (unsigned)xcc, (unsigned)nloc);
+        {
+            pg8::GemmL g{XB, (const bf16_t*)(ws + WS_W1) + (size_t)l * FF * D, M, FF, D, D}; pg8::XcdOrder S; S.init(FF, nloc, rank, xi, nx);
             pg8::EpiFF1 E{P, ssx};
-            pg8::gemm_phase<pg8::EpiFF1, pg8::StaticOrder, true, true>(lds, g, S, E);
-        }
-        xcd_barrier(bar);
-        {
-            pg8::GemmL g{P, (const bf16_t*)(ws + WS_W2) + (size_t)l * D * FF, M, D, FF, FF}; pg8::StaticOrder S; S.init(M, D, G, c);
+            pg8::gemm_phase<pg8::EpiFF1, pg8::XcdOrder, true, true>(lds, g, S, E);
+        }
+        xcd_local_barrier(ctl, (unsigned)xcc, (unsigned)nloc);
+        {
+            pg8::GemmL g{P, (const bf16_t*)(ws + WS_W2) + (size_t)l * D * FF, M, D, FF, FF}; pg8::XcdOrder S; S.init(D, nloc, rank, xi, nx);
             pg8::EpiRes E{XB, ssx};
-            pg8::gemm_phase<pg8::EpiRes, pg8::StaticOrder, true, true>(lds, g, S, E);
-        }
-        xcd_barrier(bar);
-    }
-    final_phase(XB, a.in[12], a.out);
+            pg8::gemm_phase<pg8::EpiRes, pg8::XcdOrder, true, true>(lds, g, S, E);
+        }
+        xcd_local_barrier(ctl, (unsigned)xcc, (unsigned)nloc);
+    }
+    final_phase(XB, a.in[12], a.out, rank, nloc, xi, nx);
 }
 
 extern "C" void kernel_launch(void* const* d_in, const int* in_sizes, int n_in, void* d_out, int out_size, void* d_ws, size_t ws_size, hipStream_t stream) {
```
